# Kernel tuning notes

Hardware: AMD Instinct MI355X
Metric: run time of the kernel (lower is better)

Reference implementation:

```python
"""Hybrid decoder layer (post-norm, DeepNorm residual scaling).

Each layer: one combined input projection of x feeds two causal token mixers and
their sigmoid gates. Mixer A is multi-head latent attention with low-rank
compressed KV and a decoupled rotary key. Mixer B is LongNet-style dilated
sliding-window attention with ALiBi; patterns (128,1),(512,4),(2048,16) are
merged per position using their softmax denominators. Each branch is projected
to D_MODEL, the branches are merged by per-channel sigmoid gates and passed
through one output projection. Then x <- LN(alpha*x + mixer(x)), followed by a
squared-ReLU MLP sublayer x <- LN(alpha*x + mlp(x)).

Inputs: x (BATCH, SEQ, D_MODEL) float32 plus per-layer parameters stacked on a
leading DEPTH axis. Output: (BATCH, SEQ, D_MODEL).
"""
import jax, jax.numpy as jnp
from jax import lax

D_MODEL = 1024
BATCH = 16
SEQ = 2048
DEPTH = 1

MLA_HEADS = 8
MLA_NOPE = 64
MLA_ROPE = 32
MLA_V = 64
Q_LORA = 384
KV_LORA = 256
ROPE_THETA = 10000.0
MLA_QK = MLA_NOPE + MLA_ROPE
MLA_WIDTH = MLA_HEADS * MLA_V

DIL_HEADS = 8
DIL_HEAD_DIM = 64
DIL_PATTERNS = ((128, 1), (512, 4), (2048, 16))
DIL_WIDTH = DIL_HEADS * DIL_HEAD_DIM

BLOCK = 128
N_BRANCH = 2
D_FF = 4 * D_MODEL
LN_EPS = 1e-5
RMS_EPS = 1e-6
NEG = -1e30
ALPHA = (2 * DEPTH) ** 0.25
BETA = (8 * DEPTH) ** -0.25

SPLITS = (Q_LORA,
          Q_LORA + KV_LORA,
          Q_LORA + KV_LORA + MLA_ROPE,
          Q_LORA + KV_LORA + MLA_ROPE + 3 * DIL_WIDTH)
IN_WIDTH = Q_LORA + KV_LORA + MLA_ROPE + 3 * DIL_WIDTH + N_BRANCH * D_MODEL


def layer_norm(x, g, b):
    xf = x.astype(jnp.float32)
    mu = jnp.mean(xf, axis=-1, keepdims=True)
    var = jnp.mean(jnp.square(xf - mu), axis=-1, keepdims=True)
    y = (xf - mu) * lax.rsqrt(var + LN_EPS) * g.astype(jnp.float32) + b.astype(jnp.float32)
    return y.astype(x.dtype)


def rms_norm(x, g):
    xf = x.astype(jnp.float32)
    y = xf * lax.rsqrt(jnp.mean(jnp.square(xf), axis=-1, keepdims=True) + RMS_EPS)
    return (y * g.astype(jnp.float32)).astype(x.dtype)


def apply_rope(t, pos):
    half = t.shape[-1] // 2
    inv = jnp.power(ROPE_THETA, -jnp.arange(half, dtype=jnp.float32) / half)
    ang = pos.astype(jnp.float32)[:, None] * inv[None, :]
    cos = jnp.cos(ang)[None, :, None, :]
    sin = jnp.sin(ang)[None, :, None, :]
    tf = t.astype(jnp.float32)
    t1, t2 = tf[..., :half], tf[..., half:]
    return jnp.concatenate([t1 * cos - t2 * sin, t1 * sin + t2 * cos], axis=-1).astype(t.dtype)


def alibi_slopes(n):
    return jnp.asarray([2.0 ** (-8.0 * (i + 1) / n) for i in range(n)], dtype=jnp.float32)


def mla_attention(q_a, kv_a, k_r, g_q_a, w_uq, g_kv_a, w_ukv):
    B, S, _ = q_a.shape
    pos = jnp.arange(S)
    q = (rms_norm(q_a, g_q_a) @ w_uq).reshape(B, S, MLA_HEADS, MLA_QK)
    q = jnp.concatenate([q[..., :MLA_NOPE], apply_rope(q[..., MLA_NOPE:], pos)], axis=-1)
    kv = (rms_norm(kv_a, g_kv_a) @ w_ukv).reshape(B, S, MLA_HEADS, MLA_NOPE + MLA_V)
    k_rope = apply_rope(k_r[:, :, None, :], pos)
    k = jnp.concatenate([kv[..., :MLA_NOPE],
                         jnp.broadcast_to(k_rope, (B, S, MLA_HEADS, MLA_ROPE))], axis=-1)
    v = kv[..., MLA_NOPE:]
    scale = MLA_QK ** -0.5
    nb = S // BLOCK
    q_blocks = q.reshape(B, nb, BLOCK, MLA_HEADS, MLA_QK).transpose(1, 0, 2, 3, 4)
    kpos = jnp.arange(S)

    def one_block(args):
        qb, i = args
        s = jnp.einsum('bqhd,bkhd->bhqk', qb, k).astype(jnp.float32) * scale
        qpos = i * BLOCK + jnp.arange(BLOCK)
        s = jnp.where((kpos[None, :] <= qpos[:, None])[None, None], s, NEG)
        p = jax.nn.softmax(s, axis=-1).astype(v.dtype)
        return jnp.einsum('bhqk,bkhd->bqhd', p, v)

    o = lax.map(one_block, (q_blocks, jnp.arange(nb)))
    return o.transpose(1, 0, 2, 3, 4).reshape(B, S, MLA_WIDTH)


def dilated_pattern(q, k, v, window, dilation, slopes):
    B, S, H, Dh = q.shape
    L = S // dilation
    J = window // dilation
    C = min(BLOCK, L)
    nb = -(-L // C)
    Lp = nb * C

    def to_classes(t):
        t = t.reshape(B, L, dilation, H, Dh).transpose(0, 2, 1, 3, 4)
        t = jnp.pad(t, ((0, 0), (0, 0), (0, Lp - L), (0, 0), (0, 0)))
        return t.reshape(B, dilation, nb, C, H, Dh)

    def with_prev(t):
        prev = jnp.pad(t, ((0, 0), (0, 0), (1, 0), (0, 0), (0, 0), (0, 0)))[:, :, :-1]
        return jnp.concatenate([prev, t], axis=3)

    def from_classes(t):
        X = t.shape[-1]
        t = t.reshape(B, dilation, Lp, H, X)[:, :, :L]
        return t.transpose(0, 2, 1, 3, 4).reshape(B, S, H, X)

    qc = to_classes(q)
    kc = with_prev(to_classes(k))
    vc = with_prev(to_classes(v))
    s = jnp.einsum('brnqhd,brnkhd->brnhqk', qc, kc).astype(jnp.float32) * (Dh ** -0.5)
    qi = jnp.arange(C)[:, None] + C
    ki = jnp.arange(2 * C)[None, :]
    dist = qi - ki
    valid = (dist >= 0) & (dist <= J)
    key_exists = (jnp.arange(nb)[:, None] > 0) | (jnp.arange(2 * C)[None, :] >= C)
    mask = valid[None] & key_exists[:, None, :]
    bias = -slopes[:, None, None] * (dilation * dist).astype(jnp.float32)[None]
    s = jnp.where(mask[None, None, :, None], s + bias, NEG)
    m = jnp.max(s, axis=-1)
    p = jnp.exp(s - m[..., None])
    den = jnp.sum(p, axis=-1)
    o = jnp.einsum('brnhqk,brnkhd->brnqhd', p, vc.astype(jnp.float32))
    den_t = den.transpose(0, 1, 2, 4, 3)[..., None]
    m_t = m.transpose(0, 1, 2, 4, 3)[..., None]
    return from_classes(o / den_t), from_classes(m_t), from_classes(den_t)


def dilated_attention(q, k, v):
    slopes = alibi_slopes(DIL_HEADS)
    res = [dilated_pattern(q, k, v, w, d, slopes) for (w, d) in DIL_PATTERNS]
    m_all = res[0][1]
    for r in res[1:]:
        m_all = jnp.maximum(m_all, r[1])
    num = 0.0
    tot = 0.0
    for o, m, den in res:
        wgt = den * jnp.exp(m - m_all)
        num = num + wgt * o
        tot = tot + wgt
    return (num / tot).astype(q.dtype)


def hybrid_layer(x, w_in, b_gate, g_q_a, w_uq, g_kv_a, w_ukv, w_o_mla, w_o_dil,
                 w_out, ln1_g, ln1_b, w_ff1, w_ff2, ln2_g, ln2_b):
    B, S, D = x.shape
    proj = x @ w_in
    q_a, kv_a, k_r, qkv_d, gates = jnp.split(proj, SPLITS, axis=-1)
    y_a = mla_attention(q_a, kv_a, k_r, g_q_a, w_uq, g_kv_a, w_ukv) @ w_o_mla
    qkv_d = qkv_d.reshape(B, S, 3, DIL_HEADS, DIL_HEAD_DIM)
    o_b = dilated_attention(qkv_d[:, :, 0], qkv_d[:, :, 1], qkv_d[:, :, 2])
    y_b = o_b.reshape(B, S, DIL_WIDTH) @ w_o_dil
    g = jax.nn.sigmoid(gates.reshape(B, S, N_BRANCH, D) + b_gate)
    mixed = (g[:, :, 0] * y_a + g[:, :, 1] * y_b) @ w_out
    h = layer_norm(ALPHA * x + mixed, ln1_g, ln1_b)
    f = jnp.square(jax.nn.relu(h @ w_ff1)) @ w_ff2
    return layer_norm(ALPHA * h + f, ln2_g, ln2_b)


def setup_inputs(seed: int = 0) -> dict:
    key = jax.random.key(seed)
    ks = jax.random.split(key, 20)
    f32 = jnp.float32

    def nrm(k, shape, fan_in, scale=1.0):
        return jax.random.normal(k, shape, f32) * (fan_in ** -0.5) * scale

    def gain(k, shape):
        return 1.0 + 0.02 * jax.random.normal(k, shape, f32)

    def small(k, shape):
        return 0.02 * jax.random.normal(k, shape, f32)

    L_ = DEPTH
    return {
        'x': jax.random.normal(ks[0], (BATCH, SEQ, D_MODEL), f32),
        'w_in': nrm(ks[1], (L_, D_MODEL, IN_WIDTH), D_MODEL),
        'b_gate': small(ks[2], (L_, N_BRANCH, D_MODEL)),
        'g_q_a': gain(ks[3], (L_, Q_LORA)),
        'w_uq': nrm(ks[4], (L_, Q_LORA, MLA_HEADS * MLA_QK), Q_LORA),
        'g_kv_a': gain(ks[5], (L_, KV_LORA)),
        'w_ukv': nrm(ks[6], (L_, KV_LORA, MLA_HEADS * (MLA_NOPE + MLA_V)), KV_LORA),
        'w_o_mla': nrm(ks[7], (L_, MLA_WIDTH, D_MODEL), MLA_WIDTH, BETA),
        'w_o_dil': nrm(ks[8], (L_, DIL_WIDTH, D_MODEL), DIL_WIDTH, BETA),
        'w_out': nrm(ks[9], (L_, D_MODEL, D_MODEL), D_MODEL, BETA),
        'ln1_g': gain(ks[10], (L_, D_MODEL)),
        'ln1_b': small(ks[11], (L_, D_MODEL)),
        'w_ff1': nrm(ks[12], (L_, D_MODEL, D_FF), D_MODEL, BETA),
        'w_ff2': nrm(ks[13], (L_, D_FF, D_MODEL), D_FF, BETA),
        'ln2_g': gain(ks[14], (L_, D_MODEL)),
        'ln2_b': small(ks[15], (L_, D_MODEL)),
    }


def reference(x, w_in, b_gate, g_q_a, w_uq, g_kv_a, w_ukv, w_o_mla, w_o_dil,
              w_out, ln1_g, ln1_b, w_ff1, w_ff2, ln2_g, ln2_b):
    for l in range(DEPTH):
        x = hybrid_layer(x, w_in[l], b_gate[l], g_q_a[l], w_uq[l], g_kv_a[l], w_ukv[l],
                         w_o_mla[l], w_o_dil[l], w_out[l], ln1_g[l], ln1_b[l],
                         w_ff1[l], w_ff2[l], ln2_g[l], ln2_b[l])
    return x
```

## Files before the change

kernel.hip:

```cpp
#include <hip/hip_runtime.h>
#include <hip/hip_cooperative_groups.h>
#include <cstdio>
#include <cstdint>
namespace cg = cooperative_groups;

#define LAS __attribute__((address_space(3)))
typedef unsigned short bf16_t;
typedef float f32x4 __attribute__((ext_vector_type(4)));
typedef unsigned u32x4 __attribute__((ext_vector_type(4)));
typedef unsigned u32x2 __attribute__((ext_vector_type(2)));

constexpr int BATCH = 16, SEQ = 2048, DM = 1024, M = BATCH * SEQ;
constexpr int NH = 8;
constexpr int QLORA = 384, KVLORA = 256, ROPE = 32, NOPE = 64, VD = 64, QK = 96;
constexpr int NIN = 4352;
constexpr int PSW = 768, QKVDW = 1536, GATEW = 2048;
constexpr int DFF = 4096;
constexpr float LN_EPS = 1e-5f, RMS_EPS = 1e-6f;
constexpr float ALPHA = 1.189207115002721f;
constexpr float LOG2E = 1.4426950408889634f;
constexpr float QSCALE = 0.10206207261596577f * LOG2E;

constexpr size_t MiB = 1u << 20;
constexpr size_t WS_WIN = 2 * MiB;
constexpr size_t WS_WUQ = 11 * MiB;
constexpr size_t WS_WUKV = 12 * MiB;
constexpr size_t WS_WOAB = 13 * MiB;
constexpr size_t WS_WOUT = 15 * MiB;
constexpr size_t WS_WFF1 = 17 * MiB;
constexpr size_t WS_WFF2 = 25 * MiB;
constexpr size_t WS_ROPE = 33 * MiB;
constexpr size_t WS_SUMSQ = 33 * MiB + 512 * 1024;
constexpr size_t WS_PS = 34 * MiB;
constexpr size_t WS_QKVD = 82 * MiB;
constexpr size_t WS_GATES = 178 * MiB;
constexpr size_t WS_XB = 306 * MiB;
constexpr size_t WS_KV = 370 * MiB;
constexpr size_t WS_OAB = 434 * MiB;
constexpr size_t WS_KR = 498 * MiB;
constexpr size_t WS_HID = 34 * MiB;
constexpr size_t WS_END = 500 * MiB;

__device__ __forceinline__ float bf2f(bf16_t v) { return __uint_as_float((unsigned)v << 16); }
__device__ __forceinline__ unsigned f2bf(float f) { unsigned u = __float_as_uint(f); return (u + 0x7fffu + ((u >> 16) & 1u)) >> 16; }
__device__ __forceinline__ unsigned pk2(float lo, float hi) { return f2bf(lo) | (f2bf(hi) << 16); }
__device__ __forceinline__ float lo16(unsigned u) { return __uint_as_float(u << 16); }
__device__ __forceinline__ float hi16(unsigned u) { return __uint_as_float(u & 0xffff0000u); }
__device__ __forceinline__ float wave_sum(float v) {
#pragma unroll
    for (int o = 1; o < 64; o <<= 1) v += __shfl_xor(v, o);
    return v;
}

struct Args { const float* in[16]; float* out; unsigned char* ws; int ph_lo, ph_hi; };

struct Ctx {
    int tid, lane, wave, gw, ngw; long gt, ngt;
    const float *x, *w_in, *b_gate, *g_q_a, *w_uq, *g_kv_a, *w_ukv, *w_o_mla, *w_o_dil, *w_out, *ln1_g, *ln1_b, *w_ff1, *w_ff2, *ln2_g, *ln2_b;
    float* out; unsigned char* ws;
    bf16_t *WIN, *WUQ, *WUKV, *WOAB, *WOUT, *WFF1, *WFF2, *PS, *QKVD, *GATES, *XB, *Q, *MIXIN, *KV, *T, *HB, *OAB, *KR, *HID;
    float* ROPET; float* SUMSQ;
};

__device__ __forceinline__ void transpose_item(const float* W, int Nsrc, int src_n0, const float* kscale, bf16_t* WT, int K, int dst_n0, int k0, LAS float* scr, int lane) {
#pragma unroll 8
    for (int i = 0; i < 32; ++i) {
        const int kk = 2 * i + (lane >> 5);
        float v = 0.f;
        if (src_n0 >= 0) { v = W[(size_t)(k0 + kk) * Nsrc + src_n0 + (lane & 31)]; if (kscale) v *= kscale[k0 + kk]; }
        scr[kk * 33 + (lane & 31)] = v;
    }
    asm volatile("s_waitcnt lgkmcnt(0)" ::: "memory");
    const int c = lane & 7;
#pragma unroll
    for (int j = 0; j < 4; ++j) {
        const int n = (lane >> 3) + 8 * j; const LAS float* s = scr + (8 * c) * 33 + n;
        u32x4 o; o.x = pk2(s[0 * 33], s[1 * 33]); o.y = pk2(s[2 * 33], s[3 * 33]); o.z = pk2(s[4 * 33], s[5 * 33]); o.w = pk2(s[6 * 33], s[7 * 33]);
        *(u32x4*)(WT + (size_t)(dst_n0 + n) * K + k0 + 8 * c) = o;
    }
    asm volatile("s_waitcnt lgkmcnt(0)" ::: "memory");
}
__device__ __forceinline__ bool tr_matrix(int& r, const float* W, int K, int Nsrc, int Ndst, bool in_map, const float* kscale, bf16_t* WT, int dst_row_off, LAS float* scr, int lane) {
    const int nblk = Ndst / 32, items = (K / 64) * nblk;
    if (r >= items) { r -= items; return false; }
    const int kb = r / nblk, nb = r % nblk, n0 = nb * 32;
    int src = n0;
    if (in_map) src = (n0 < 672) ? n0 : (n0 < 768 ? -1 : n0 - 96);
    transpose_item(W, Nsrc, src, kscale, WT, K, dst_row_off + n0, kb * 64, scr, lane);
    return true;
}
__device__ __forceinline__ void p0_prologue(Ctx& C, LAS unsigned char* lds) {
    LAS float* scr = (LAS float*)(lds + C.wave * 16384);
    constexpr int NITEMS = 16 * 136 + 6 * 24 + 4 * 32 + 8 * 32 + 8 * 32 + 16 * 32 + 16 * 128 + 64 * 32;
    for (int it = C.gw; it < NITEMS; it += C.ngw) {
        int r = it;
        if (tr_matrix(r, C.w_in, 1024, 4256, NIN, true, nullptr, C.WIN, 0, scr, C.lane)) continue;
        if (tr_matrix(r, C.w_uq, QLORA, 768, 768, false, C.g_q_a, C.WUQ, 0, scr, C.lane)) continue;
        if (tr_matrix(r, C.w_ukv, KVLORA, 1024, 1024, false, C.g_kv_a, C.WUKV, 0, scr, C.lane)) continue;
        if (tr_matrix(r, C.w_o_mla, 512, 1024, 1024, false, nullptr, C.WOAB, 0, scr, C.lane)) continue;
        if (tr_matrix(r, C.w_o_dil, 512, 1024, 1024, false, nullptr, C.WOAB, 1024, scr, C.lane)) continue;
        if (tr_matrix(r, C.w_out, 1024, 1024, 1024, false, nullptr, C.WOUT, 0, scr, C.lane)) continue;
        if (tr_matrix(r, C.w_ff1, 1024, 4096, 4096, false, nullptr, C.WFF1, 0, scr, C.lane)) continue;
        tr_matrix(r, C.w_ff2, 4096, 1024, 1024, false, nullptr, C.WFF2, 0, scr, C.lane);
    }
    {
        const f32x4* xs = (const f32x4*)C.x; u32x2* xd = (u32x2*)C.XB; const long n4 = (long)M * DM / 4;
        for (long i = C.gt; i < n4; i += C.ngt) { const f32x4 v = xs[i]; u32x2 o; o.x = pk2(v.x, v.y); o.y = pk2(v.z, v.w); xd[i] = o; }
    }
    for (long i = C.gt; i < SEQ * 16; i += C.ngt) {
        const int pos = (int)(i >> 4), j = (int)(i & 15);
        const float inv = powf(10000.0f, -(float)j / 16.0f); const float ang = (float)pos * inv;
        C.ROPET[2 * i] = cosf(ang); C.ROPET[2 * i + 1] = sinf(ang);
    }
    for (long i = C.gt; i < (long)M * 2; i += C.ngt) C.SUMSQ[i] = 0.f;
}

template <class F> __device__ __forceinline__ void naive_gemm(Ctx& C, const bf16_t* A, int lda, const bf16_t* Bt, int ldb, int Mr, int N, int K, F epi) {
    const int n4 = N / 4; const long total = (long)Mr * n4;
    for (long idx = C.gt; idx < total; idx += C.ngt) {
        const int m = (int)(idx / n4), n0 = (int)(idx % n4) * 4;
        float a0 = 0.f, a1 = 0.f, a2 = 0.f, a3 = 0.f, ss = 0.f;
        const bf16_t* ar = A + (size_t)m * lda; const bf16_t* br = Bt + (size_t)n0 * ldb;
        for (int k = 0; k < K; k += 8) {
            const u32x4 av = *(const u32x4*)(ar + k);
            const u32x4 b0 = *(const u32x4*)(br + k), b1 = *(const u32x4*)(br + ldb + k), b2 = *(const u32x4*)(br + 2 * ldb + k), b3 = *(const u32x4*)(br + 3 * ldb + k);
#pragma unroll
            for (int e = 0; e < 4; ++e) {
                const float al = lo16(av[e]), ah = hi16(av[e]);
                ss += al * al + ah * ah;
                a0 += al * lo16(b0[e]) + ah * hi16(b0[e]); a1 += al * lo16(b1[e]) + ah * hi16(b1[e]);
                a2 += al * lo16(b2[e]) + ah * hi16(b2[e]); a3 += al * lo16(b3[e]) + ah * hi16(b3[e]);
            }
        }
        epi(m, n0, a0, a1, a2, a3, ss);
    }
}
__device__ __forceinline__ float sigmoidf_(float v) { return 1.0f / (1.0f + __expf(-v)); }

__device__ __forceinline__ void p1_naive(Ctx& C) {
    naive_gemm(C, C.XB, DM, C.WIN, DM, M, NIN, DM, [&](int m, int n0, float a0, float a1, float a2, float a3, float) {
        u32x2 o;
        if (n0 < PSW) { o.x = pk2(a0, a1); o.y = pk2(a2, a3); *(u32x2*)(C.PS + (size_t)m * PSW + n0) = o; }
        else if (n0 < PSW + QKVDW) { o.x = pk2(a0, a1); o.y = pk2(a2, a3); *(u32x2*)(C.QKVD + (size_t)m * QKVDW + (n0 - PSW)) = o; }
        else { const int g = n0 - PSW - QKVDW; const f32x4 b = *(const f32x4*)(C.b_gate + g);
            o.x = pk2(sigmoidf_(a0 + b.x), sigmoidf_(a1 + b.y)); o.y = pk2(sigmoidf_(a2 + b.z), sigmoidf_(a3 + b.w)); *(u32x2*)(C.GATES + (size_t)m * GATEW + g) = o; }
    });
}
__device__ __forceinline__ void p2_naive(Ctx& C) {
    naive_gemm(C, C.PS, PSW, C.WUQ, QLORA, M, 768, QLORA, [&](int m, int n0, float a0, float a1, float a2, float a3, float ss) {
        const float rs = rsqrtf(ss * (1.0f / QLORA) + RMS_EPS) * QSCALE;
        u32x2 o; o.x = pk2(a0 * rs, a1 * rs); o.y = pk2(a2 * rs, a3 * rs); *(u32x2*)(C.Q + (size_t)m * 768 + n0) = o;
    });
    naive_gemm(C, C.PS + QLORA, PSW, C.WUKV, KVLORA, M, 1024, KVLORA, [&](int m, int n0, float a0, float a1, float a2, float a3, float ss) {
        const float rs = rsqrtf(ss * (1.0f / KVLORA) + RMS_EPS);
        u32x2 o; o.x = pk2(a0 * rs, a1 * rs); o.y = pk2(a2 * rs, a3 * rs); *(u32x2*)(C.KV + (size_t)m * 1024 + n0) = o;
    });
    for (long idx = C.gt; idx < (long)M * 16; idx += C.ngt) {
        const int m = (int)(idx >> 4), j = (int)(idx & 15), pos = m % SEQ;
        const float c = C.ROPET[2 * (pos * 16 + j)], s = C.ROPET[2 * (pos * 16 + j) + 1];
        const float t1 = bf2f(C.PS[(size_t)m * PSW + 640 + j]), t2 = bf2f(C.PS[(size_t)m * PSW + 656 + j]);
        C.KR[(size_t)m * 32 + j] = (bf16_t)f2bf(t1 * c - t2 * s); C.KR[(size_t)m * 32 + 16 + j] = (bf16_t)f2bf(t1 * s + t2 * c);
    }
}
__device__ __forceinline__ void p2b_naive_qrope(Ctx& C) {
    for (long idx = C.gt; idx < (long)M * NH * 16; idx += C.ngt) {
        const int j = (int)(idx & 15), h = (int)((idx >> 4) & 7), m = (int)(idx >> 7), pos = m % SEQ;
        const float c = C.ROPET[2 * (pos * 16 + j)], s = C.ROPET[2 * (pos * 16 + j) + 1];
        bf16_t* p = C.Q + (size_t)m * 768 + h * 96 + 64 + j;
        const float t1 = bf2f(p[0]), t2 = bf2f(p[16]);
        p[0] = (bf16_t)f2bf(t1 * c - t2 * s); p[16] = (bf16_t)f2bf(t1 * s + t2 * c);
    }
}

__device__ __forceinline__ void p3_naive_mla(Ctx& C) {
    for (long idx = C.gt; idx < (long)BATCH * NH * SEQ; idx += C.ngt) {
        const int q = (int)(idx % SEQ), h = (int)((idx / SEQ) % NH), b = (int)(idx / (SEQ * NH));
        const size_t m = (size_t)b * SEQ + q;
        u32x4 qv[12];
#pragma unroll
        for (int i = 0; i < 12; ++i) qv[i] = *(const u32x4*)(C.Q + m * 768 + h * 96 + i * 8);
        float o[64];
#pragma unroll
        for (int d = 0; d < 64; ++d) o[d] = 0.f;
        float mx = -1e30f, l = 0.f;
        const int kmax = __builtin_amdgcn_readfirstlane(q | 63);
        for (int k = 0; k <= kmax; ++k) {
            const size_t mk = (size_t)b * SEQ + k;
            const bf16_t* kp = C.KV + mk * 1024 + h * 128; const bf16_t* rp = C.KR + mk * 32;
            float s = 0.f;
#pragma unroll
            for (int i = 0; i < 8; ++i) { const u32x4 kv = *(const u32x4*)(kp + i * 8);
#pragma unroll
                for (int e = 0; e < 4; ++e) s += lo16(qv[i][e]) * lo16(kv[e]) + hi16(qv[i][e]) * hi16(kv[e]); }
#pragma unroll
            for (int i = 0; i < 4; ++i) { const u32x4 kv = *(const u32x4*)(rp + i * 8);
#pragma unroll
                for (int e = 0; e < 4; ++e) s += lo16(qv[8 + i][e]) * lo16(kv[e]) + hi16(qv[8 + i][e]) * hi16(kv[e]); }
            if (k <= q) {
                const float mn = fmaxf(mx, s), f = exp2f(mx - mn), p = exp2f(s - mn);
                l = l * f + p; mx = mn;
#pragma unroll
                for (int i = 0; i < 8; ++i) { const u32x4 vv = *(const u32x4*)(kp + 64 + i * 8);
#pragma unroll
                    for (int e = 0; e < 4; ++e) { o[i * 8 + 2 * e] = o[i * 8 + 2 * e] * f + p * lo16(vv[e]); o[i * 8 + 2 * e + 1] = o[i * 8 + 2 * e + 1] * f + p * hi16(vv[e]); } }
            }
        }
        const float il = 1.0f / l;
        bf16_t* op = C.OAB + m * 512 + h * 64;
#pragma unroll
        for (int i = 0; i < 8; ++i) { u32x4 w; w.x = pk2(o[i * 8] * il, o[i * 8 + 1] * il); w.y = pk2(o[i * 8 + 2] * il, o[i * 8 + 3] * il); w.z = pk2(o[i * 8 + 4] * il, o[i * 8 + 5] * il); w.w = pk2(o[i * 8 + 6] * il, o[i * 8 + 7] * il); *(u32x4*)(op + i * 8) = w; }
    }
}
__device__ __forceinline__ void p3_naive_dil(Ctx& C) {
    for (long idx = C.gt; idx < (long)BATCH * NH * SEQ; idx += C.ngt) {
        const int t = (int)(idx % SEQ), h = (int)((idx / SEQ) % NH), b = (int)(idx / (SEQ * NH));
        const size_t m = (size_t)b * SEQ + t;
        const float slope = exp2f(-(float)(h + 1));
        u32x4 qv[8];
#pragma unroll
        for (int i = 0; i < 8; ++i) qv[i] = *(const u32x4*)(C.QKVD + m * QKVDW + h * 64 + i * 8);
        float num[64];
#pragma unroll
        for (int d = 0; d < 64; ++d) num[d] = 0.f;
        float m_all = -1e30f, tot = 0.f;
        for (int p = 0; p < 3; ++p) {
            const int dil = (p == 0) ? 1 : (p == 1 ? 4 : 16);
            float o[64];
#pragma unroll
            for (int d = 0; d < 64; ++d) o[d] = 0.f;
            float mx = -1e30f, l = 0.f;
            for (int j = 0; j <= 128; ++j) {
                const int tk = t - j * dil; if (tk < 0) break;
                const bf16_t* kp = C.QKVD + ((size_t)b * SEQ + tk) * QKVDW + 512 + h * 64;
                float s = 0.f;
#pragma unroll
                for (int i = 0; i < 8; ++i) { const u32x4 kv = *(const u32x4*)(kp + i * 8);
#pragma unroll
                    for (int e = 0; e < 4; ++e) s += lo16(qv[i][e]) * lo16(kv[e]) + hi16(qv[i][e]) * hi16(kv[e]); }
                s = s * 0.125f - slope * (float)(dil * j);
                const float mn = fmaxf(mx, s), f = __expf(mx - mn), pe = __expf(s - mn);
                l = l * f + pe; mx = mn;
#pragma unroll
                for (int i = 0; i < 8; ++i) { const u32x4 vv = *(const u32x4*)(kp + 512 + i * 8);
#pragma unroll
                    for (int e = 0; e < 4; ++e) { o[i * 8 + 2 * e] = o[i * 8 + 2 * e] * f + pe * lo16(vv[e]); o[i * 8 + 2 * e + 1] = o[i * 8 + 2 * e + 1] * f + pe * hi16(vv[e]); } }
            }
            const float mn = fmaxf(m_all, mx), fa = __expf(m_all - mn), fb = __expf(mx - mn);
            tot = tot * fa + l * fb; m_all = mn;
#pragma unroll
            for (int d = 0; d < 64; ++d) num[d] = num[d] * fa + o[d] * fb;
        }
        const float it = 1.0f / tot;
        bf16_t* op = C.OAB + ((size_t)M + m) * 512 + h * 64;
#pragma unroll
        for (int i = 0; i < 8; ++i) { u32x4 w; w.x = pk2(num[i * 8] * it, num[i * 8 + 1] * it); w.y = pk2(num[i * 8 + 2] * it, num[i * 8 + 3] * it); w.z = pk2(num[i * 8 + 4] * it, num[i * 8 + 5] * it); w.w = pk2(num[i * 8 + 6] * it, num[i * 8 + 7] * it); *(u32x4*)(op + i * 8) = w; }
    }
}
__device__ __forceinline__ void p4_naive(Ctx& C) {
    naive_gemm(C, C.OAB, 512, C.WOAB, 512, M, 1024, 512, [&](int m, int n0, float a0, float a1, float a2, float a3, float) {
        const u32x2 g = *(const u32x2*)(C.GATES + (size_t)m * GATEW + n0);
        u32x2 o; o.x = pk2(a0 * lo16(g.x), a1 * hi16(g.x)); o.y = pk2(a2 * lo16(g.y), a3 * hi16(g.y)); *(u32x2*)(C.T + (size_t)m * 1024 + n0) = o;
    });
}
__device__ __forceinline__ void p4b_naive(Ctx& C) {
    naive_gemm(C, C.OAB + (size_t)M * 512, 512, C.WOAB + (size_t)1024 * 512, 512, M, 1024, 512, [&](int m, int n0, float a0, float a1, float a2, float a3, float) {
        const u32x2 g = *(const u32x2*)(C.GATES + (size_t)m * GATEW + 1024 + n0); const u32x2 t = *(const u32x2*)(C.T + (size_t)m * 1024 + n0);
        u32x2 o; o.x = pk2(lo16(t.x) + a0 * lo16(g.x), hi16(t.x) + a1 * hi16(g.x)); o.y = pk2(lo16(t.y) + a2 * lo16(g.y), hi16(t.y) + a3 * hi16(g.y)); *(u32x2*)(C.MIXIN + (size_t)m * 1024 + n0) = o;
    });
}
__device__ __forceinline__ void p5_naive(Ctx& C) {
    naive_gemm(C, C.MIXIN, 1024, C.WOUT, 1024, M, 1024, 1024, [&](int m, int n0, float a0, float a1, float a2, float a3, float) {
        const f32x4 xv = *(const f32x4*)(C.x + (size_t)m * DM + n0);
        *(f32x4*)(C.out + (size_t)m * DM + n0) = (f32x4){ALPHA * xv.x + a0, ALPHA * xv.y + a1, ALPHA * xv.z + a2, ALPHA * xv.w + a3};
    });
}
__device__ __forceinline__ void ln_rows(Ctx& C, const float* g, const float* bta, bf16_t* hb) {
    for (int m = C.gw; m < M; m += C.ngw) {
        f32x4* xr = (f32x4*)(C.out + (size_t)m * DM) + C.lane;
        f32x4 v[4]; float s = 0.f;
#pragma unroll
        for (int j = 0; j < 4; ++j) { v[j] = xr[64 * j]; s += (v[j].x + v[j].y) + (v[j].z + v[j].w); }
        const float mean = wave_sum(s) * (1.f / DM); float s2 = 0.f;
#pragma unroll
        for (int j = 0; j < 4; ++j) { v[j] = v[j] - mean; s2 += (v[j].x * v[j].x + v[j].y * v[j].y) + (v[j].z * v[j].z + v[j].w * v[j].w); }
        const float rstd = rsqrtf(wave_sum(s2) * (1.f / DM) + LN_EPS);
#pragma unroll
        for (int j = 0; j < 4; ++j) {
            const f32x4 gg = ((const f32x4*)g)[C.lane + 64 * j], bb = ((const f32x4*)bta)[C.lane + 64 * j];
            const f32x4 o = v[j] * rstd * gg + bb; xr[64 * j] = o;
            if (hb) { u32x2 w; w.x = pk2(o.x, o.y); w.y = pk2(o.z, o.w); ((u32x2*)(hb + (size_t)m * DM))[C.lane + 64 * j] = w; }
        }
    }
}
__device__ __forceinline__ void p7_naive(Ctx& C) {
    naive_gemm(C, C.HB, DM, C.WFF1, DM, M, DFF, DM, [&](int m, int n0, float a0, float a1, float a2, float a3, float) {
        a0 = fmaxf(a0, 0.f); a1 = fmaxf(a1, 0.f); a2 = fmaxf(a2, 0.f); a3 = fmaxf(a3, 0.f);
        u32x2 o; o.x = pk2(a0 * a0, a1 * a1); o.y = pk2(a2 * a2, a3 * a3); *(u32x2*)(C.HID + (size_t)m * DFF + n0) = o;
    });
}
__device__ __forceinline__ void p8_naive(Ctx& C) {
    naive_gemm(C, C.HID, DFF, C.WFF2, DFF, M, DM, DFF, [&](int m, int n0, float a0, float a1, float a2, float a3, float) {
        f32x4* p = (f32x4*)(C.out + (size_t)m * DM + n0); const f32x4 hv = *p;
        *p = (f32x4){ALPHA * hv.x + a0, ALPHA * hv.y + a1, ALPHA * hv.z + a2, ALPHA * hv.w + a3};
    });
}

namespace pg8 {
typedef short bf16x8 __attribute__((ext_vector_type(8)));
constexpr int BM = 256, BK = 64, HALF = 128, HTB = HALF * BK * 2, STAGE_BYTES = 8 * HTB, NXCD = 8, WGM = 8;
__host__ __device__ __forceinline__ int lds_byte(int r, int c) { const int st = (r >> 4) * 2 + (c >> 5), rr = r & 15, cc = c & 31, ob = rr * 64 + cc * 2; return st * 1024 + (ob ^ (((ob >> 9) & 1) << 5)); }
__host__ __device__ __forceinline__ void stage_rc(int b, int& R, int& C) { const int st = b / 1024, sb = b % 1024, swz = sb ^ (((sb >> 9) & 1) << 5); R = (st >> 1) * 16 + swz / 64; C = (st & 1) * 32 + (swz % 64) / 2; }
__host__ __device__ __forceinline__ int perm32(int rho) { const int n = rho >> 4, i = rho & 15; return 8 * (i >> 2) + 4 * n + (i & 3); }
struct Unit { int pm, pn; };
struct Gemm { const bf16_t* A; const bf16_t* Bt; int K, lda, ldb; };
__device__ __forceinline__ void swz_tile(int L, int nM, int nN, Unit& u) {
    const int nwg = nM * nN; int wgid = L;
    { const int q = nwg / NXCD, r = nwg % NXCD, xcd = wgid % NXCD, off = wgid / NXCD; wgid = (xcd < r ? xcd * (q + 1) : r * (q + 1) + (xcd - r) * q) + off; }
    const int nig = WGM * nN, gid = wgid / nig, fm = gid * WGM, gsz = (nM - fm) < WGM ? (nM - fm) : WGM;
    u.pm = fm + ((wgid % nig) % gsz); u.pn = (wgid % nig) / gsz;
}
struct StaticOrder {
    int nM, nN, nwg, G, c;
    __device__ void init(int Mr, int N, int G_, int c_) { nM = Mr / BM; nN = N / BM; nwg = nM * nN; G = G_; c = c_; }
    __device__ bool next(int i, Unit& u) const { const long L = (long)i * G + c; if (L >= nwg) return false; swz_tile((int)L, nM, nN, u); return true; }
};
struct PairOrder {
    int nM, nN, nwg, G, c;
    __device__ void init(int Mr, int N, int G_, int c_) { nM = Mr / BM; nN = N / BM; nwg = nM * nN; G = G_; c = c_; }
    __device__ bool next(int i, Unit& u) const { const long L = (long)(i >> 1) * G + c; if (L >= nwg) return false; swz_tile((int)L, nM, nN, u); if (i & 1) { u.pm += nM; u.pn += nN; } return true; }
};
__device__ __forceinline__ unsigned cvt_pk_bf16(float lo, float hi) { unsigned r; asm volatile("v_cvt_pk_bf16_f32 %0, %1, %2" : "=v"(r) : "v"(lo), "v"(hi)); return r; }

template <class Epi, class Sched, bool ALIGN_EPI>
__device__ __forceinline__ void gemm_phase(LAS unsigned char* lds, const Gemm g, const Sched& S, const Epi& E) {
    const int tid = threadIdx.x, wid = __builtin_amdgcn_readfirstlane(tid >> 6), lane = tid & 63, wr = wid >> 2, wc = wid & 3, fr = lane & 15, fq = lane >> 4;
    const int K = g.K, nt = K / BK;
    unsigned voffA[2], voffB[2];
#pragma unroll
    for (int i = 0; i < 2; ++i) { int R, C; stage_rc(tid * 16 + i * 8192, R, C); const int Rb = Epi::PERM ? ((R & ~31) + perm32(R & 31)) : R;
        voffA[i] = (unsigned)(R * g.lda + C) * 2u; voffB[i] = (unsigned)(Rb * g.ldb + C) * 2u; }
    const size_t kstep = (size_t)(BK * 2);
    const size_t hstepA = (size_t)HALF * g.lda * 2, hstepB = (size_t)HALF * g.ldb * 2;
    const size_t tstepA = 2 * hstepA, tstepB = 2 * hstepB;
    const unsigned ldsw = (unsigned)wid * 1024u;
    const int aoff = lds_byte(wr * 64 + fr, fq * 8), boff = lds_byte(wc * 32 + fr, fq * 8);
#define PG8_SA(b, h) (((b) * 2 + (h)) * HTB)
#define PG8_SB(b, h) ((4 + (b) * 2 + (h)) * HTB)
#define PG8_STAGE(bufoff, gbase, voff) do { _Pragma("unroll") for (int _i = 0; _i < 2; ++_i) \
        __builtin_amdgcn_global_load_lds((const unsigned*)((const char*)(gbase) + (voff)[_i]), (LAS unsigned*)(lds + (bufoff) + ldsw + _i * 8192), 16, 0, 0); } while (0)
#define PG8_LDA(dst, b, h) do { _Pragma("unroll") for (int m = 0; m < 4; ++m) _Pragma("unroll") for (int k = 0; k < 2; ++k) dst[m][k] = *(const LAS bf16x8*)(lds + PG8_SA(b, h) + aoff + m * 2048 + k * 1024); } while (0)
#define PG8_LDB(dst, b, h) do { _Pragma("unroll") for (int n = 0; n < 2; ++n) _Pragma("unroll") for (int k = 0; k < 2; ++k) dst[n][k] = *(const LAS bf16x8*)(lds + PG8_SB(b, h) + boff + n * 2048 + k * 1024); } while (0)
#define PG8_MMA(ai, bj, At, Bt) do { __builtin_amdgcn_s_setprio(1); _Pragma("unroll") for (int m = 0; m < 4; ++m) _Pragma("unroll") for (int n = 0; n < 2; ++n) _Pragma("unroll") for (int k = 0; k < 2; ++k) \
        acc[ai][bj][m][n] = __builtin_amdgcn_mfma_f32_16x16x32_bf16(Bt[n][k], At[m][k], acc[ai][bj][m][n], 0, 0, 0); __builtin_amdgcn_s_setprio(0); } while (0)
#define PG8_WAIT_V(n) asm volatile("s_waitcnt vmcnt(" #n ")" ::: "memory")
#define PG8_WAIT_L(n) asm volatile("s_waitcnt lgkmcnt(" #n ")" ::: "memory")
#define PG8_BAR __builtin_amdgcn_s_barrier()
#define PG8_SCHED __builtin_amdgcn_sched_barrier(0)
    Unit cur, nxt; int ui = 0;
    if (!S.next(0, cur)) return;
    f32x4 acc[2][2][4][2];
#pragma unroll
    for (int a = 0; a < 2; ++a)
#pragma unroll
        for (int b = 0; b < 2; ++b)
#pragma unroll
            for (int m = 0; m < 4; ++m)
#pragma unroll
                for (int n = 0; n < 2; ++n) acc[a][b][m][n] = (f32x4){0.f, 0.f, 0.f, 0.f};
    bf16x8 At[4][2], B0[2][2], B1[2][2];
    const char* cA = (const char*)g.A + (size_t)cur.pm * tstepA; const char* cB = (const char*)g.Bt + (size_t)cur.pn * tstepB;
    PG8_STAGE(PG8_SB(0, 0), cB, voffB); PG8_STAGE(PG8_SB(0, 1), cB + hstepB, voffB); PG8_STAGE(PG8_SA(0, 0), cA, voffA); PG8_STAGE(PG8_SA(0, 1), cA + hstepA, voffA);
    if (wr == 1) PG8_BAR;
    PG8_WAIT_V(2); PG8_BAR;
    PG8_STAGE(PG8_SB(1, 0), cB + kstep, voffB); PG8_STAGE(PG8_SA(1, 0), cA + kstep, voffA); PG8_STAGE(PG8_SB(1, 1), cB + hstepB + kstep, voffB);
    PG8_WAIT_V(6); PG8_BAR;
    for (;;) {
        const bool has_next = S.next(ui + 1, nxt);
        const char* nA = has_next ? (const char*)g.A + (size_t)nxt.pm * tstepA : cA; const char* nB = has_next ? (const char*)g.Bt + (size_t)nxt.pn * tstepB : cB;
#pragma nounroll
        for (int t = 0; t < nt; t += 2) {
            const bool last = (t == nt - 2);
            const char* a1 = cA + (size_t)(t + 1) * kstep;
            const char* a2 = last ? nA : cA + (size_t)(t + 2) * kstep; const char* b2 = last ? nB : cB + (size_t)(t + 2) * kstep;
            const char* a3 = a2 + kstep; const char* b3 = b2 + kstep;
            PG8_LDB(B0, 0, 0); PG8_LDB(B1, 0, 1); PG8_SCHED; PG8_LDA(At, 0, 0); PG8_STAGE(PG8_SA(1, 1), a1 + hstepA, voffA);
            PG8_WAIT_V(8); PG8_WAIT_L(0); PG8_BAR; PG8_MMA(0, 0, At, B0); PG8_MMA(0, 1, At, B1); PG8_BAR; PG8_SCHED;
            PG8_LDA(At, 0, 1); PG8_STAGE(PG8_SB(0, 0), b2, voffB); PG8_STAGE(PG8_SB(0, 1), b2 + hstepB, voffB); PG8_STAGE(PG8_SA(0, 0), a2, voffA);
            PG8_WAIT_V(8); PG8_WAIT_L(0); PG8_BAR; PG8_MMA(1, 0, At, B0); PG8_MMA(1, 1, At, B1); PG8_BAR; PG8_SCHED;
            PG8_LDB(B0, 1, 0); PG8_LDB(B1, 1, 1); PG8_SCHED; PG8_LDA(At, 1, 0); PG8_STAGE(PG8_SA(0, 1), a2 + hstepA, voffA);
            PG8_WAIT_V(8); PG8_WAIT_L(0); PG8_BAR; PG8_MMA(0, 0, At, B0); PG8_MMA(0, 1, At, B1); PG8_BAR; PG8_SCHED;
            PG8_LDA(At, 1, 1); PG8_STAGE(PG8_SB(1, 0), b3, voffB); PG8_STAGE(PG8_SB(1, 1), b3 + hstepB, voffB); PG8_STAGE(PG8_SA(1, 0), a3, voffA);
            PG8_WAIT_V(8); PG8_WAIT_L(0); PG8_BAR; PG8_MMA(1, 0, At, B0); PG8_MMA(1, 1, At, B1); PG8_BAR; PG8_SCHED;
        }
        if constexpr (ALIGN_EPI) { if (wr == 0) PG8_BAR; }
        E(acc, cur, wr, wc, fr, fq);
        if (!has_next) break;
#pragma unroll
        for (int a = 0; a < 2; ++a)
#pragma unroll
            for (int b = 0; b < 2; ++b)
#pragma unroll
                for (int m = 0; m < 4; ++m)
#pragma unroll
                    for (int n = 0; n < 2; ++n) acc[a][b][m][n] = (f32x4){0.f, 0.f, 0.f, 0.f};
        cur = nxt; cA = nA; cB = nB; ++ui;
        if constexpr (ALIGN_EPI) { if (wr == 1) PG8_BAR; }
    }
    PG8_WAIT_V(0);
    if constexpr (!ALIGN_EPI) { if (wr == 0) PG8_BAR; }
    PG8_BAR;
#undef PG8_SA
#undef PG8_SB
#undef PG8_STAGE
#undef PG8_LDA
#undef PG8_LDB
#undef PG8_MMA
#undef PG8_WAIT_V
#undef PG8_WAIT_L
#undef PG8_BAR
#undef PG8_SCHED
}

typedef f32x4 AccT[2][2][4][2];
__device__ __forceinline__ float sigm(float v) { return __builtin_amdgcn_rcpf(1.0f + __builtin_amdgcn_exp2f(-LOG2E * v)); }
__device__ __forceinline__ u32x4 pack8(const f32x4 v0, const f32x4 v1) { u32x4 w; w.x = cvt_pk_bf16(v0[0], v0[1]); w.y = cvt_pk_bf16(v0[2], v0[3]); w.z = cvt_pk_bf16(v1[0], v1[1]); w.w = cvt_pk_bf16(v1[2], v1[3]); return w; }

struct EpiIn {
    static constexpr bool PERM = true;
    bf16_t *PS, *QKVD, *GATES; const float* b_gate; float* SUMSQ;
    __device__ __forceinline__ void operator()(const AccT& acc, const Unit& u, int wr, int wc, int fr, int fq) const {
        const int row0 = u.pm * BM + wr * 64 + fr;
        int kind, ldc, colt; bf16_t* base;
        if (u.pn < 3) { kind = 0; base = PS; ldc = PSW; colt = u.pn * BM; } else if (u.pn < 9) { kind = 1; base = QKVD; ldc = QKVDW; colt = (u.pn - 3) * BM; } else { kind = 2; base = GATES; ldc = GATEW; colt = (u.pn - 9) * BM; }
        const int col0 = colt + wc * 32 + 8 * fq;
        f32x4 bv[2][2];
#pragma unroll
        for (int bj = 0; bj < 2; ++bj)
#pragma unroll
            for (int n = 0; n < 2; ++n) bv[bj][n] = (kind == 2) ? *(const f32x4*)(b_gate + col0 + bj * HALF + 4 * n) : (f32x4){0.f, 0.f, 0.f, 0.f};
#pragma unroll
        for (int ai = 0; ai < 2; ++ai)
#pragma unroll
            for (int m = 0; m < 4; ++m) { const int row = row0 + ai * HALF + m * 16; bf16_t* rowp = base + (size_t)row * ldc + col0;
#pragma unroll
                for (int bj = 0; bj < 2; ++bj) { f32x4 v0 = acc[ai][bj][m][0], v1 = acc[ai][bj][m][1];
                    if (kind == 2) { v0 += bv[bj][0]; v1 += bv[bj][1];
#pragma unroll
                        for (int e = 0; e < 4; ++e) { v0[e] = sigm(v0[e]); v1[e] = sigm(v1[e]); } }
                    *(u32x4*)(rowp + bj * HALF) = pack8(v0, v1);
                    if (kind == 0) {
                        float ss = (v0[0] * v0[0] + v0[1] * v0[1]) + (v0[2] * v0[2] + v0[3] * v0[3]) + (v1[0] * v1[0] + v1[1] * v1[1]) + (v1[2] * v1[2] + v1[3] * v1[3]);
                        ss += __shfl_xor(ss, 16); ss += __shfl_xor(ss, 32);
                        const int t = (u.pn == 0) ? 0 : (u.pn == 1 ? bj : (bj == 0 ? 1 : -1));
                        if (fq == 0 && t >= 0) atomicAdd(SUMSQ + (size_t)row * 2 + t, ss);
                    } } }
    }
};
struct EpiQ {
    static constexpr bool PERM = false;
    bf16_t* Q; const float* SUMSQ; const float* ROPET;
    __device__ __forceinline__ void operator()(const AccT& acc, const Unit& u, int wr, int wc, int fr, int fq) const {
        const int row0 = u.pm * BM + wr * 64 + fr;
#pragma unroll
        for (int ai = 0; ai < 2; ++ai)
#pragma unroll
            for (int m = 0; m < 4; ++m) { const int row = row0 + ai * HALF + m * 16; const int pos = row & (SEQ - 1);
                const float rs = rsqrtf(SUMSQ[(size_t)row * 2] * (1.0f / QLORA) + RMS_EPS) * QSCALE;
#pragma unroll
                for (int bj = 0; bj < 2; ++bj) { const int g32 = u.pn * 8 + bj * 4 + wc; const bool rope = (g32 % 3) == 2;
                    f32x4 v0 = acc[ai][bj][m][0] * rs, v1 = acc[ai][bj][m][1] * rs;
                    if (rope) { const f32x4 c0 = *(const f32x4*)(ROPET + (size_t)(pos * 16 + 4 * fq) * 2), c1 = *(const f32x4*)(ROPET + (size_t)(pos * 16 + 4 * fq) * 2 + 4);
                        const float cs[4] = {c0[0], c0[2], c1[0], c1[2]}, sn[4] = {c0[1], c0[3], c1[1], c1[3]};
                        f32x4 o0, o1;
#pragma unroll
                        for (int e = 0; e < 4; ++e) { o0[e] = v0[e] * cs[e] - v1[e] * sn[e]; o1[e] = v0[e] * sn[e] + v1[e] * cs[e]; }
                        v0 = o0; v1 = o1; }
                    bf16_t* p = Q + (size_t)row * 768 + u.pn * BM + bj * HALF + wc * 32 + 4 * fq;
                    u32x2 w0, w1; w0.x = cvt_pk_bf16(v0[0], v0[1]); w0.y = cvt_pk_bf16(v0[2], v0[3]); w1.x = cvt_pk_bf16(v1[0], v1[1]); w1.y = cvt_pk_bf16(v1[2], v1[3]);
                    *(u32x2*)p = w0; *(u32x2*)(p + 16) = w1; }
                asm volatile("" ::: "memory"); __builtin_amdgcn_sched_barrier(0); }
    }
};
struct EpiKV {
    static constexpr bool PERM = true;
    bf16_t* KV; const float* SUMSQ;
    __device__ __forceinline__ void operator()(const AccT& acc, const Unit& u, int wr, int wc, int fr, int fq) const {
        const int row0 = u.pm * BM + wr * 64 + fr, col0 = u.pn * BM + wc * 32 + 8 * fq;
#pragma unroll
        for (int ai = 0; ai < 2; ++ai)
#pragma unroll
            for (int m = 0; m < 4; ++m) { const int row = row0 + ai * HALF + m * 16;
                const float rs = rsqrtf(SUMSQ[(size_t)row * 2 + 1] * (1.0f / KVLORA) + RMS_EPS);
#pragma unroll
                for (int bj = 0; bj < 2; ++bj) *(u32x4*)(KV + (size_t)row * 1024 + col0 + bj * HALF) = pack8(acc[ai][bj][m][0] * rs, acc[ai][bj][m][1] * rs);
                asm volatile("" ::: "memory"); }
    }
};
struct EpiMix {
    static constexpr bool PERM = true;
    const bf16_t* GATES; bf16_t* T; bf16_t* MIXIN;
    __device__ __forceinline__ void operator()(const AccT& acc, const Unit& u, int wr, int wc, int fr, int fq) const {
        const bool second = u.pm >= 128; const int pm = second ? u.pm - 128 : u.pm, pn = second ? u.pn - 4 : u.pn;
        const int row0 = pm * BM + wr * 64 + fr, col0 = pn * BM + wc * 32 + 8 * fq;
#pragma unroll
        for (int ai = 0; ai < 2; ++ai)
#pragma unroll
            for (int m = 0; m < 4; ++m) { const int row = row0 + ai * HALF + m * 16;
#pragma unroll
                for (int bj = 0; bj < 2; ++bj) { const int col = col0 + bj * HALF;
                    const u32x4 g = *(const u32x4*)(GATES + (size_t)row * GATEW + (second ? 1024 : 0) + col);
                    f32x4 v0 = acc[ai][bj][m][0], v1 = acc[ai][bj][m][1];
                    v0[0] *= lo16(g.x); v0[1] *= hi16(g.x); v0[2] *= lo16(g.y); v0[3] *= hi16(g.y); v1[0] *= lo16(g.z); v1[1] *= hi16(g.z); v1[2] *= lo16(g.w); v1[3] *= hi16(g.w);
                    if (second) { const u32x4 t = *(const u32x4*)(T + (size_t)row * 1024 + col);
                        v0[0] += lo16(t.x); v0[1] += hi16(t.x); v0[2] += lo16(t.y); v0[3] += hi16(t.y); v1[0] += lo16(t.z); v1[1] += hi16(t.z); v1[2] += lo16(t.w); v1[3] += hi16(t.w);
                        *(u32x4*)(MIXIN + (size_t)row * 1024 + col) = pack8(v0, v1); }
                    else *(u32x4*)(T + (size_t)row * 1024 + col) = pack8(v0, v1); } }
    }
};
struct EpiRes {
    static constexpr bool PERM = false;
    const float* base; float* out;
    __device__ __forceinline__ void operator()(const AccT& acc, const Unit& u, int wr, int wc, int fr, int fq) const {
        const int row0 = u.pm * BM + wr * 64 + fr, col0 = u.pn * BM + wc * 32 + 4 * fq;
#pragma unroll
        for (int ai = 0; ai < 2; ++ai)
#pragma unroll
            for (int m = 0; m < 4; ++m) { const size_t off = (size_t)(row0 + ai * HALF + m * 16) * DM + col0;
#pragma unroll
                for (int bj = 0; bj < 2; ++bj)
#pragma unroll
                    for (int n = 0; n < 2; ++n) { const f32x4 bs = *(const f32x4*)(base + off + bj * HALF + n * 16); *(f32x4*)(out + off + bj * HALF + n * 16) = bs * ALPHA + acc[ai][bj][m][n]; } }
    }
};
struct EpiSqRelu {
    static constexpr bool PERM = true;
    bf16_t* H;
    __device__ __forceinline__ void operator()(const AccT& acc, const Unit& u, int wr, int wc, int fr, int fq) const {
        const int row0 = u.pm * BM + wr * 64 + fr, col0 = u.pn * BM + wc * 32 + 8 * fq;
#pragma unroll
        for (int ai = 0; ai < 2; ++ai)
#pragma unroll
            for (int m = 0; m < 4; ++m) { bf16_t* rowp = H + (size_t)(row0 + ai * HALF + m * 16) * DFF + col0;
#pragma unroll
                for (int bj = 0; bj < 2; ++bj) { f32x4 v0 = acc[ai][bj][m][0], v1 = acc[ai][bj][m][1];
#pragma unroll
                    for (int e = 0; e < 4; ++e) { const float a = fmaxf(v0[e], 0.f), b = fmaxf(v1[e], 0.f); v0[e] = a * a; v1[e] = b * b; }
                    *(u32x4*)(rowp + bj * HALF) = pack8(v0, v1); } }
    }
};
}

namespace fa {
typedef short bf16x8 __attribute__((ext_vector_type(8)));
typedef short s16x4 __attribute__((ext_vector_type(4)));
typedef short v4i16_t __attribute__((ext_vector_type(4)));
typedef float f32x16 __attribute__((ext_vector_type(16)));
constexpr int VBUF = 4096;
__device__ __forceinline__ s16x4 vtr(LAS const unsigned char* p) { return __builtin_bit_cast(s16x4, __builtin_amdgcn_ds_read_tr16_b64_v4i16((LAS v4i16_t*)p)); }
__device__ __forceinline__ unsigned cvtpk(float lo, float hi) { unsigned r; asm volatile("v_cvt_pk_bf16_f32 %0, %1, %2" : "=v"(r) : "v"(lo), "v"(hi)); return r; }
struct State { f32x16 o0, o1; float m, l; };
__device__ __forceinline__ void st_init(State& st) { st.o0 = f32x16{}; st.o1 = f32x16{}; st.m = -1e30f; st.l = 0.f; }
__device__ __forceinline__ void v_store(LAS unsigned char* vb, const u32x4 (&vr)[4], int lane) {
#pragma unroll
    for (int i = 0; i < 4; ++i) { const int key = (i * 64 + lane) >> 3, c = lane & 7; *(LAS u32x4*)(vb + (c >> 2) * 2048 + key * 64 + (c & 3) * 16) = vr[i]; }
}
__device__ __forceinline__ void softmax_pv(State& st, f32x16& t, LAS const unsigned char* vb, int lane) {
    float mx = fmaxf(fmaxf(t[0], t[1]), fmaxf(t[2], t[3]));
#pragma unroll
    for (int r = 4; r < 16; r += 4) mx = fmaxf(mx, fmaxf(fmaxf(t[r], t[r + 1]), fmaxf(t[r + 2], t[r + 3])));
    mx = fmaxf(mx, __shfl_xor(mx, 32));
    const float mn = fmaxf(st.m, mx);
    if (__any(mn > st.m)) { const float sc = __builtin_amdgcn_exp2f(st.m - mn); st.l *= sc; st.o0 *= sc; st.o1 *= sc; st.m = mn; }
    float sum = 0.f;
#pragma unroll
    for (int r = 0; r < 16; ++r) { t[r] = __builtin_amdgcn_exp2f(t[r] - mn); sum += t[r]; }
    st.l += sum;
    u32x4 w0, w1;
    w0.x = cvtpk(t[0], t[1]); w0.y = cvtpk(t[2], t[3]); w0.z = cvtpk(t[4], t[5]); w0.w = cvtpk(t[6], t[7]);
    w1.x = cvtpk(t[8], t[9]); w1.y = cvtpk(t[10], t[11]); w1.z = cvtpk(t[12], t[13]); w1.w = cvtpk(t[14], t[15]);
    const bf16x8 pf0 = __builtin_bit_cast(bf16x8, w0), pf1 = __builtin_bit_cast(bf16x8, w1);
    LAS const unsigned char* vp = vb + (4 * (lane >> 5) + ((lane & 15) >> 2)) * 64 + (16 * ((lane >> 4) & 1) + 4 * (lane & 3)) * 2;
#define FA_VF(d0, s) ([&]() { const s16x4 a = vtr(vp + (d0) * 2048 + (s) * 1024), b = vtr(vp + (d0) * 2048 + (s) * 1024 + 512); return (bf16x8){a[0], a[1], a[2], a[3], b[0], b[1], b[2], b[3]}; }())
    const bf16x8 v00 = FA_VF(0, 0), v01 = FA_VF(0, 1), v10 = FA_VF(1, 0), v11 = FA_VF(1, 1);
#undef FA_VF
    st.o0 = __builtin_amdgcn_mfma_f32_32x32x16_bf16(v00, pf0, st.o0, 0, 0, 0);
    st.o1 = __builtin_amdgcn_mfma_f32_32x32x16_bf16(v10, pf0, st.o1, 0, 0, 0);
    st.o0 = __builtin_amdgcn_mfma_f32_32x32x16_bf16(v01, pf1, st.o0, 0, 0, 0);
    st.o1 = __builtin_amdgcn_mfma_f32_32x32x16_bf16(v11, pf1, st.o1, 0, 0, 0);
}
__device__ __forceinline__ void o_store(State& st, bf16_t* orow, int lane) {
    const float lt = st.l + __shfl_xor(st.l, 32); const float il = 1.0f / lt; const int hi = lane >> 5;
#pragma unroll
    for (int rr = 0; rr < 4; ++rr) {
        u32x2 a, b; a.x = cvtpk(st.o0[4 * rr] * il, st.o0[4 * rr + 1] * il); a.y = cvtpk(st.o0[4 * rr + 2] * il, st.o0[4 * rr + 3] * il);
        b.x = cvtpk(st.o1[4 * rr] * il, st.o1[4 * rr + 1] * il); b.y = cvtpk(st.o1[4 * rr + 2] * il, st.o1[4 * rr + 3] * il);
        *(u32x2*)(orow + 8 * rr + 4 * hi) = a; *(u32x2*)(orow + 32 + 8 * rr + 4 * hi) = b;
    }
}
__device__ __forceinline__ void mla_item(const bf16_t* Q, const bf16_t* KV, const bf16_t* KR, bf16_t* O, int b, int h, int qt, LAS unsigned char* vl, int lane) {
    const int r32 = lane & 31, hi = lane >> 5;
    const size_t mq = (size_t)b * SEQ + 32 * qt + r32;
    bf16x8 qf[6];
#pragma unroll
    for (int ds = 0; ds < 6; ++ds) qf[ds] = *(const bf16x8*)(Q + mq * 768 + h * 96 + 16 * ds + 8 * hi);
    State st; st_init(st);
    bf16x8 kn[6]; u32x4 vr[4];
#define MLA_LOAD(kt) do { const size_t mk_ = (size_t)b * SEQ + 32 * (kt) + r32; \
        _Pragma("unroll") for (int ds = 0; ds < 4; ++ds) kn[ds] = *(const bf16x8*)(KV + mk_ * 1024 + h * 128 + 16 * ds + 8 * hi); \
        _Pragma("unroll") for (int e = 0; e < 2; ++e) kn[4 + e] = *(const bf16x8*)(KR + mk_ * 32 + 16 * e + 8 * hi); \
        _Pragma("unroll") for (int i = 0; i < 4; ++i) vr[i] = *(const u32x4*)(KV + ((size_t)b * SEQ + 32 * (kt) + ((i * 64 + lane) >> 3)) * 1024 + h * 128 + 64 + (lane & 7) * 8); } while (0)
    MLA_LOAD(0);
    v_store(vl, vr, lane);
    for (int kt = 0; kt <= qt; ++kt) {
        bf16x8 kf[6];
#pragma unroll
        for (int ds = 0; ds < 6; ++ds) kf[ds] = kn[ds];
        if (kt < qt) MLA_LOAD(kt + 1);
        f32x16 s = f32x16{};
#pragma unroll
        for (int ds = 0; ds < 6; ++ds) s = __builtin_amdgcn_mfma_f32_32x32x16_bf16(kf[ds], qf[ds], s, 0, 0, 0);
        if (kt == qt) {
#pragma unroll
            for (int r = 0; r < 16; ++r) { const int key = (r & 3) + 8 * (r >> 2) + 4 * hi; if (key > r32) s[r] = -INFINITY; }
        }
        asm volatile("" ::: "memory");
        softmax_pv(st, s, vl + (kt & 1) * VBUF, lane);
        asm volatile("" ::: "memory");
        if (kt < qt) v_store(vl + ((kt + 1) & 1) * VBUF, vr, lane);
    }
#undef MLA_LOAD
    o_store(st, O + mq * 512 + h * 64, lane);
}
__device__ __forceinline__ void dil_item(const bf16_t* QKVD, bf16_t* O, int b, int h, int r, int pb, LAS unsigned char* vl, int lane) {
    const int r32 = lane & 31, hi = lane >> 5;
    const size_t mq = (size_t)b * SEQ + 4 * (32 * pb + r32) + r;
    bf16x8 qf[4];
#pragma unroll
    for (int ds = 0; ds < 4; ++ds) qf[ds] = *(const bf16x8*)(QKVD + mq * QKVDW + h * 64 + 16 * ds + 8 * hi);
    const float slope2 = __builtin_amdgcn_exp2f(-(float)(h + 1)) * LOG2E;
    constexpr float C1 = 0.125f * LOG2E;
    State st; st_init(st);
    const int nt = (pb + 1) + (pb >= 1 ? 6 : 3);
    bf16x8 kn[4]; u32x4 vr[4];
#define DIL_TILE(t, rho, kb) do { if ((t) <= pb) { rho = r; kb = (t); } else { const int u_ = (t) - (pb + 1); if (pb >= 1) { rho = (r + 1 + (u_ >> 1)) & 3; kb = pb - 1 + (u_ & 1); } else { rho = (r + 1 + u_) & 3; kb = 0; } } } while (0)
#define DIL_LOAD(rho, kb) do { const size_t mk_ = (size_t)b * SEQ + 4 * (32 * (kb) + r32) + (rho); \
        _Pragma("unroll") for (int ds = 0; ds < 4; ++ds) kn[ds] = *(const bf16x8*)(QKVD + mk_ * QKVDW + 512 + h * 64 + 16 * ds + 8 * hi); \
        _Pragma("unroll") for (int i = 0; i < 4; ++i) vr[i] = *(const u32x4*)(QKVD + ((size_t)b * SEQ + 4 * (32 * (kb) + ((i * 64 + lane) >> 3)) + (rho)) * QKVDW + 1024 + h * 64 + (lane & 7) * 8); } while (0)
    int rho, kb; DIL_TILE(0, rho, kb);
    DIL_LOAD(rho, kb);
    v_store(vl, vr, lane);
    for (int t = 0; t < nt; ++t) {
        bf16x8 kf[4];
#pragma unroll
        for (int ds = 0; ds < 4; ++ds) kf[ds] = kn[ds];
        const int dbase = 128 * (pb - kb) + (r - rho);
        int rho2 = 0, kb2 = 0;
        if (t + 1 < nt) { DIL_TILE(t + 1, rho2, kb2); DIL_LOAD(rho2, kb2); }
        f32x16 s = f32x16{};
#pragma unroll
        for (int ds = 0; ds < 4; ++ds) s = __builtin_amdgcn_mfma_f32_32x32x16_bf16(kf[ds], qf[ds], s, 0, 0, 0);
        const int dl = dbase + 4 * r32 - 16 * hi;
#pragma unroll
        for (int rg = 0; rg < 16; ++rg) {
            const int d = dl - 4 * ((rg & 3) + 8 * (rg >> 2));
            const int w = (d <= 128 ? 1 : 0) + (((d & 3) == 0 && d <= 512) ? 1 : 0) + ((d & 15) == 0 ? 1 : 0);
            const float lw = (d < 0 || w == 0) ? -INFINITY : (w == 1 ? 0.f : (w == 2 ? 1.f : 1.5849625007f));
            s[rg] = s[rg] * C1 - slope2 * (float)d + lw;
        }
        asm volatile("" ::: "memory");
        softmax_pv(st, s, vl + (t & 1) * VBUF, lane);
        asm volatile("" ::: "memory");
        if (t + 1 < nt) v_store(vl + ((t + 1) & 1) * VBUF, vr, lane);
        rho = rho2; kb = kb2;
    }
#undef DIL_TILE
#undef DIL_LOAD
    o_store(st, O + ((size_t)M + mq) * 512 + h * 64, lane);
}
}
__device__ __forceinline__ void p3_fast_mla_only(Ctx& C, LAS unsigned char* lds) {
    LAS unsigned char* vl = lds + C.wave * (2 * fa::VBUF);
    for (int pid = C.gw; pid < BATCH * NH * 32; pid += C.ngw) {
        const int bh = pid >> 5, sidx = pid & 31;
        fa::mla_item(C.Q, C.KV, C.KR, C.OAB, bh >> 3, bh & 7, 63 - sidx, vl, C.lane);
        fa::mla_item(C.Q, C.KV, C.KR, C.OAB, bh >> 3, bh & 7, sidx, vl, C.lane);
    }
}
__device__ __forceinline__ void p3_fast_dil_only(Ctx& C, LAS unsigned char* lds) {
    LAS unsigned char* vl = lds + C.wave * (2 * fa::VBUF);
    for (int pid = C.gw; pid < BATCH * NH * 32; pid += C.ngw) {
        const int bh = pid >> 5, r = (pid >> 3) & 3, sidx = pid & 7;
        fa::dil_item(C.QKVD, C.OAB, bh >> 3, bh & 7, r, 15 - sidx, vl, C.lane);
        fa::dil_item(C.QKVD, C.OAB, bh >> 3, bh & 7, r, sidx, vl, C.lane);
    }
}
__device__ __forceinline__ void p3_fast(Ctx& C, LAS unsigned char* lds) {
    LAS unsigned char* vl = lds + C.wave * (2 * fa::VBUF);
    for (int pid = C.gw; pid < BATCH * NH * 32; pid += C.ngw) {
        const int bh = pid >> 5, sidx = pid & 31;
        fa::mla_item(C.Q, C.KV, C.KR, C.OAB, bh >> 3, bh & 7, 63 - sidx, vl, C.lane);
        fa::mla_item(C.Q, C.KV, C.KR, C.OAB, bh >> 3, bh & 7, sidx, vl, C.lane);
    }
    for (int pid = C.gw; pid < BATCH * NH * 32; pid += C.ngw) {
        const int bh = pid >> 5, r = (pid >> 3) & 3, sidx = pid & 7;
        fa::dil_item(C.QKVD, C.OAB, bh >> 3, bh & 7, r, 15 - sidx, vl, C.lane);
        fa::dil_item(C.QKVD, C.OAB, bh >> 3, bh & 7, r, sidx, vl, C.lane);
    }
}

#ifndef F_IN
#define F_IN 1
#endif
#ifndef F_UP
#define F_UP 1
#endif
#ifndef F_MIX
#define F_MIX 1
#endif
#ifndef F_OUT
#define F_OUT 1
#endif
#ifndef F_FF1
#define F_FF1 1
#endif
#ifndef F_FF2
#define F_FF2 1
#endif
#ifndef F_ATTN
#define F_ATTN 1
#endif
__device__ __forceinline__ void kr_rope(Ctx& C) {
    for (long idx = C.gt; idx < (long)M * 16; idx += C.ngt) {
        const int m = (int)(idx >> 4), j = (int)(idx & 15), pos = m % SEQ;
        const float c = C.ROPET[2 * (pos * 16 + j)], s = C.ROPET[2 * (pos * 16 + j) + 1];
        const float t1 = bf2f(C.PS[(size_t)m * PSW + 640 + j]), t2 = bf2f(C.PS[(size_t)m * PSW + 656 + j]);
        C.KR[(size_t)m * 32 + j] = (bf16_t)f2bf(t1 * c - t2 * s); C.KR[(size_t)m * 32 + 16 + j] = (bf16_t)f2bf(t1 * s + t2 * c);
    }
}

constexpr int NTHREADS = 512;
constexpr int LDS_BYTES = 147456;
constexpr int NPHASES = 12;

__global__ void __launch_bounds__(NTHREADS, 2) fwd_megakernel(Args args) {
    extern __shared__ __attribute__((aligned(16))) unsigned char lds_raw[];
    LAS unsigned char* lds = (LAS unsigned char*)lds_raw;
    cg::grid_group grid = cg::this_grid();
    Ctx C;
    C.tid = threadIdx.x; C.lane = C.tid & 63; C.wave = __builtin_amdgcn_readfirstlane(C.tid >> 6);
    C.gw = blockIdx.x * (NTHREADS / 64) + C.wave; C.ngw = gridDim.x * (NTHREADS / 64);
    C.gt = (long)blockIdx.x * NTHREADS + C.tid; C.ngt = (long)gridDim.x * NTHREADS;
    C.x = args.in[0]; C.w_in = args.in[1]; C.b_gate = args.in[2]; C.g_q_a = args.in[3]; C.w_uq = args.in[4]; C.g_kv_a = args.in[5]; C.w_ukv = args.in[6];
    C.w_o_mla = args.in[7]; C.w_o_dil = args.in[8]; C.w_out = args.in[9]; C.ln1_g = args.in[10]; C.ln1_b = args.in[11]; C.w_ff1 = args.in[12]; C.w_ff2 = args.in[13];
    C.ln2_g = args.in[14]; C.ln2_b = args.in[15]; C.out = args.out; C.ws = args.ws;
    unsigned char* ws = args.ws;
    C.WIN = (bf16_t*)(ws + WS_WIN); C.WUQ = (bf16_t*)(ws + WS_WUQ); C.WUKV = (bf16_t*)(ws + WS_WUKV); C.WOAB = (bf16_t*)(ws + WS_WOAB); C.WOUT = (bf16_t*)(ws + WS_WOUT);
    C.WFF1 = (bf16_t*)(ws + WS_WFF1); C.WFF2 = (bf16_t*)(ws + WS_WFF2); C.ROPET = (float*)(ws + WS_ROPE); C.SUMSQ = (float*)(ws + WS_SUMSQ);
    C.PS = (bf16_t*)(ws + WS_PS); C.QKVD = (bf16_t*)(ws + WS_QKVD); C.GATES = (bf16_t*)(ws + WS_GATES); C.XB = (bf16_t*)(ws + WS_XB); C.Q = C.XB; C.MIXIN = C.XB;
    C.KV = (bf16_t*)(ws + WS_KV); C.T = C.KV; C.HB = C.KV; C.OAB = (bf16_t*)(ws + WS_OAB); C.KR = (bf16_t*)(ws + WS_KR); C.HID = (bf16_t*)(ws + WS_HID);

    const int G = gridDim.x, cu = blockIdx.x;
#define SYNC() grid.sync()
    p0_prologue(C, lds); SYNC();
#if F_IN
    { pg8::Gemm g{C.XB, C.WIN, DM, DM, DM}; pg8::StaticOrder S; S.init(M, NIN, G, cu);
      pg8::EpiIn E{C.PS, C.QKVD, C.GATES, C.b_gate, C.SUMSQ};
      pg8::gemm_phase<pg8::EpiIn, pg8::StaticOrder, true>(lds, g, S, E); }
    SYNC();
#else
    p1_naive(C); SYNC();
#endif
#if F_UP
#ifndef T_NOQ
    { pg8::Gemm g{C.PS, C.WUQ, QLORA, PSW, QLORA}; pg8::StaticOrder S; S.init(M, 768, G, cu);
      pg8::EpiQ E{C.Q, C.SUMSQ, C.ROPET};
      pg8::gemm_phase<pg8::EpiQ, pg8::StaticOrder, true>(lds, g, S, E); }
#endif
#ifndef T_NOKV
    { pg8::Gemm g{C.PS + QLORA, C.WUKV, KVLORA, PSW, KVLORA}; pg8::StaticOrder S; S.init(M, 1024, G, cu);
      pg8::EpiKV E{C.KV, C.SUMSQ};
      pg8::gemm_phase<pg8::EpiKV, pg8::StaticOrder, true>(lds, g, S, E); }
#endif
    kr_rope(C);
    SYNC();
#else
    p2_naive(C); SYNC();
    p2b_naive_qrope(C); SYNC();
#endif
#if F_ATTN == 1
    p3_fast(C, lds);
#elif F_ATTN == 2
    p3_naive_mla(C); p3_fast_dil_only(C, lds);
#elif F_ATTN == 3
    p3_fast_mla_only(C, lds); p3_naive_dil(C);
#else
    p3_naive_mla(C); p3_naive_dil(C);
#endif
    SYNC();
#if F_MIX
    { pg8::Gemm g{C.OAB, C.WOAB, 512, 512, 512}; pg8::PairOrder S; S.init(M, 1024, G, cu);
      pg8::EpiMix E{C.GATES, C.T, C.MIXIN};
      pg8::gemm_phase<pg8::EpiMix, pg8::PairOrder, true>(lds, g, S, E); }
    SYNC();
#else
    p4_naive(C); SYNC();
    p4b_naive(C); SYNC();
#endif
#if F_OUT
    { pg8::Gemm g{C.MIXIN, C.WOUT, DM, DM, DM}; pg8::StaticOrder S; S.init(M, DM, G, cu);
      pg8::EpiRes E{C.x, C.out};
      pg8::gemm_phase<pg8::EpiRes, pg8::StaticOrder, true>(lds, g, S, E); }
    SYNC();
#else
    p5_naive(C); SYNC();
#endif
    ln_rows(C, C.ln1_g, C.ln1_b, C.HB); SYNC();
#if F_FF1
    { pg8::Gemm g{C.HB, C.WFF1, DM, DM, DM}; pg8::StaticOrder S; S.init(M, DFF, G, cu);
      pg8::EpiSqRelu E{C.HID};
      pg8::gemm_phase<pg8::EpiSqRelu, pg8::StaticOrder, true>(lds, g, S, E); }
    SYNC();
#else
    p7_naive(C); SYNC();
#endif
#if F_FF2
    { pg8::Gemm g{C.HID, C.WFF2, DFF, DFF, DFF}; pg8::StaticOrder S; S.init(M, DM, G, cu);
      pg8::EpiRes E{C.out, C.out};
      pg8::gemm_phase<pg8::EpiRes, pg8::StaticOrder, true>(lds, g, S, E); }
    SYNC();
#else
    p8_naive(C); SYNC();
#endif
    ln_rows(C, C.ln2_g, C.ln2_b, nullptr);
#undef SYNC
}

extern "C" void kernel_launch(void* const* d_in, const int* in_sizes, int n_in, void* d_out, int out_size, void* d_ws, size_t ws_size, hipStream_t stream) {
    static int grid = 0;
    if (grid == 0) {
        if (n_in != 16 || in_sizes[0] != M * DM || out_size != M * DM || ws_size < WS_END) {
            fprintf(stderr, "kernel_launch: unexpected shapes: n_in %d in0 %d out %d ws %zu (need >= %zu)\n", n_in, n_in > 0 ? in_sizes[0] : -1, out_size, ws_size, (size_t)WS_END);
            grid = -1; return;
        }
        int dev = 0, cus = 0, per_cu = 0;
        (void)hipGetDevice(&dev);
        (void)hipDeviceGetAttribute(&cus, hipDeviceAttributeMultiprocessorCount, dev);
        (void)hipFuncSetAttribute((const void*)fwd_megakernel, hipFuncAttributeMaxDynamicSharedMemorySize, LDS_BYTES);
        (void)hipOccupancyMaxActiveBlocksPerMultiprocessor(&per_cu, (const void*)fwd_megakernel, NTHREADS, LDS_BYTES);
        if (per_cu < 1) { fprintf(stderr, "kernel_launch: occupancy query returned %d\n", per_cu); per_cu = 1; }
        (void)hipGetLastError();
        grid = cus * per_cu;
    }
    if (grid < 0) return;
    Args a{};
    for (int i = 0; i < 16; ++i) a.in[i] = (const float*)d_in[i];
    a.out = (float*)d_out; a.ws = (unsigned char*)d_ws; a.ph_lo = 0; a.ph_hi = NPHASES;
    void* kargs[] = {&a};
    hipError_t e = hipLaunchCooperativeKernel((const void*)fwd_megakernel, dim3(grid), dim3(NTHREADS), kargs, LDS_BYTES, stream);
    if (e != hipSuccess) fprintf(stderr, "cooperative launch failed: %s (grid %d)\n", hipGetErrorString(e), grid);
}
```

Measured before the change: 1.907 ms.

## Replace cooperative grid.sync with hierarchical per-XCD atomic barrier and restructure epilogues

Swaps grid.sync between phases for a custom two-level barrier: blocks first arrive on a per-XCD counter, then one representative per XCD arrives on a top-level counter. The barrier words are zeroed with a memset before each launch. The GEMM epilogues (Q, KV, Mix, Res) are reworked to issue their global loads in batches before the math, and lane/thread ids are recomputed rather than kept in the context struct. Several F_PROBE timing hooks that duplicate phases are added but stay off by default. The barrier relies on spin-waits with a timeout cap, which adds a risk of hangs or a silent timeout fallback if the XCD counting is wrong.

After: 1.689 ms. 1.13x faster.

```diff
diff --git a/kernel.hip b/kernel.hip
--- a/kernel.hip
+++ b/kernel.hip
@@ -54,8 +54,10 @@
 
 struct Args { const float* in[16]; float* out; unsigned char* ws; int ph_lo, ph_hi; };
 
+__device__ __forceinline__ int lane_id() { int t = threadIdx.x; asm volatile("" : "+v"(t)); return t & 63; }
+__device__ __forceinline__ long gt_id() { return (long)blockIdx.x * 512 + threadIdx.x; }
 struct Ctx {
-    int tid, lane, wave, gw, ngw; long gt, ngt;
+    int wave, gw, ngw; long ngt;
     const float *x, *w_in, *b_gate, *g_q_a, *w_uq, *g_kv_a, *w_ukv, *w_o_mla, *w_o_dil, *w_out, *ln1_g, *ln1_b, *w_ff1, *w_ff2, *ln2_g, *ln2_b;
     float* out; unsigned char* ws;
     bf16_t *WIN, *WUQ, *WUKV, *WOAB, *WOUT, *WFF1, *WFF2, *PS, *QKVD, *GATES, *XB, *Q, *MIXIN, *KV, *T, *HB, *OAB, *KR, *HID;
@@ -94,30 +96,30 @@
     constexpr int NITEMS = 16 * 136 + 6 * 24 + 4 * 32 + 8 * 32 + 8 * 32 + 16 * 32 + 16 * 128 + 64 * 32;
     for (int it = C.gw; it < NITEMS; it += C.ngw) {
         int r = it;
-        if (tr_matrix(r, C.w_in, 1024, 4256, NIN, true, nullptr, C.WIN, 0, scr, C.lane)) continue;
-        if (tr_matrix(r, C.w_uq, QLORA, 768, 768, false, C.g_q_a, C.WUQ, 0, scr, C.lane)) continue;
-        if (tr_matrix(r, C.w_ukv, KVLORA, 1024, 1024, false, C.g_kv_a, C.WUKV, 0, scr, C.lane)) continue;
-        if (tr_matrix(r, C.w_o_mla, 512, 1024, 1024, false, nullptr, C.WOAB, 0, scr, C.lane)) continue;
-        if (tr_matrix(r, C.w_o_dil, 512, 1024, 1024, false, nullptr, C.WOAB, 1024, scr, C.lane)) continue;
-        if (tr_matrix(r, C.w_out, 1024, 1024, 1024, false, nullptr, C.WOUT, 0, scr, C.lane)) continue;
-        if (tr_matrix(r, C.w_ff1, 1024, 4096, 4096, false, nullptr, C.WFF1, 0, scr, C.lane)) continue;
-        tr_matrix(r, C.w_ff2, 4096, 1024, 1024, false, nullptr, C.WFF2, 0, scr, C.lane);
+        if (tr_matrix(r, C.w_in, 1024, 4256, NIN, true, nullptr, C.WIN, 0, scr, lane_id())) continue;
+        if (tr_matrix(r, C.w_uq, QLORA, 768, 768, false, C.g_q_a, C.WUQ, 0, scr, lane_id())) continue;
+        if (tr_matrix(r, C.w_ukv, KVLORA, 1024, 1024, false, C.g_kv_a, C.WUKV, 0, scr, lane_id())) continue;
+        if (tr_matrix(r, C.w_o_mla, 512, 1024, 1024, false, nullptr, C.WOAB, 0, scr, lane_id())) continue;
+        if (tr_matrix(r, C.w_o_dil, 512, 1024, 1024, false, nullptr, C.WOAB, 1024, scr, lane_id())) continue;
+        if (tr_matrix(r, C.w_out, 1024, 1024, 1024, false, nullptr, C.WOUT, 0, scr, lane_id())) continue;
+        if (tr_matrix(r, C.w_ff1, 1024, 4096, 4096, false, nullptr, C.WFF1, 0, scr, lane_id())) continue;
+        tr_matrix(r, C.w_ff2, 4096, 1024, 1024, false, nullptr, C.WFF2, 0, scr, lane_id());
     }
     {
         const f32x4* xs = (const f32x4*)C.x; u32x2* xd = (u32x2*)C.XB; const long n4 = (long)M * DM / 4;
-        for (long i = C.gt; i < n4; i += C.ngt) { const f32x4 v = xs[i]; u32x2 o; o.x = pk2(v.x, v.y); o.y = pk2(v.z, v.w); xd[i] = o; }
-    }
-    for (long i = C.gt; i < SEQ * 16; i += C.ngt) {
+        for (long i = gt_id(); i < n4; i += C.ngt) { const f32x4 v = xs[i]; u32x2 o; o.x = pk2(v.x, v.y); o.y = pk2(v.z, v.w); xd[i] = o; }
+    }
+    for (long i = gt_id(); i < SEQ * 16; i += C.ngt) {
         const int pos = (int)(i >> 4), j = (int)(i & 15);
         const float inv = powf(10000.0f, -(float)j / 16.0f); const float ang = (float)pos * inv;
         C.ROPET[2 * i] = cosf(ang); C.ROPET[2 * i + 1] = sinf(ang);
     }
-    for (long i = C.gt; i < (long)M * 2; i += C.ngt) C.SUMSQ[i] = 0.f;
+    for (long i = gt_id(); i < (long)M * 2; i += C.ngt) C.SUMSQ[i] = 0.f;
 }
 
 template <class F> __device__ __forceinline__ void naive_gemm(Ctx& C, const bf16_t* A, int lda, const bf16_t* Bt, int ldb, int Mr, int N, int K, F epi) {
     const int n4 = N / 4; const long total = (long)Mr * n4;
-    for (long idx = C.gt; idx < total; idx += C.ngt) {
+    for (long idx = gt_id(); idx < total; idx += C.ngt) {
         const int m = (int)(idx / n4), n0 = (int)(idx % n4) * 4;
         float a0 = 0.f, a1 = 0.f, a2 = 0.f, a3 = 0.f, ss = 0.f;
         const bf16_t* ar = A + (size_t)m * lda; const bf16_t* br = Bt + (size_t)n0 * ldb;
@@ -155,7 +157,7 @@
         const float rs = rsqrtf(ss * (1.0f / KVLORA) + RMS_EPS);
         u32x2 o; o.x = pk2(a0 * rs, a1 * rs); o.y = pk2(a2 * rs, a3 * rs); *(u32x2*)(C.KV + (size_t)m * 1024 + n0) = o;
     });
-    for (long idx = C.gt; idx < (long)M * 16; idx += C.ngt) {
+    for (long idx = gt_id(); idx < (long)M * 16; idx += C.ngt) {
         const int m = (int)(idx >> 4), j = (int)(idx & 15), pos = m % SEQ;
         const float c = C.ROPET[2 * (pos * 16 + j)], s = C.ROPET[2 * (pos * 16 + j) + 1];
         const float t1 = bf2f(C.PS[(size_t)m * PSW + 640 + j]), t2 = bf2f(C.PS[(size_t)m * PSW + 656 + j]);
@@ -163,7 +165,7 @@
     }
 }
 __device__ __forceinline__ void p2b_naive_qrope(Ctx& C) {
-    for (long idx = C.gt; idx < (long)M * NH * 16; idx += C.ngt) {
+    for (long idx = gt_id(); idx < (long)M * NH * 16; idx += C.ngt) {
         const int j = (int)(idx & 15), h = (int)((idx >> 4) & 7), m = (int)(idx >> 7), pos = m % SEQ;
         const float c = C.ROPET[2 * (pos * 16 + j)], s = C.ROPET[2 * (pos * 16 + j) + 1];
         bf16_t* p = C.Q + (size_t)m * 768 + h * 96 + 64 + j;
@@ -173,7 +175,7 @@
 }
 
 __device__ __forceinline__ void p3_naive_mla(Ctx& C) {
-    for (long idx = C.gt; idx < (long)BATCH * NH * SEQ; idx += C.ngt) {
+    for (long idx = gt_id(); idx < (long)BATCH * NH * SEQ; idx += C.ngt) {
         const int q = (int)(idx % SEQ), h = (int)((idx / SEQ) % NH), b = (int)(idx / (SEQ * NH));
         const size_t m = (size_t)b * SEQ + q;
         u32x4 qv[12];
@@ -212,7 +214,7 @@
     }
 }
 __device__ __forceinline__ void p3_naive_dil(Ctx& C) {
-    for (long idx = C.gt; idx < (long)BATCH * NH * SEQ; idx += C.ngt) {
+    for (long idx = gt_id(); idx < (long)BATCH * NH * SEQ; idx += C.ngt) {
         const int t = (int)(idx % SEQ), h = (int)((idx / SEQ) % NH), b = (int)(idx / (SEQ * NH));
         const size_t m = (size_t)b * SEQ + t;
         const float slope = exp2f(-(float)(h + 1));
@@ -274,9 +276,9 @@
         *(f32x4*)(C.out + (size_t)m * DM + n0) = (f32x4){ALPHA * xv.x + a0, ALPHA * xv.y + a1, ALPHA * xv.z + a2, ALPHA * xv.w + a3};
     });
 }
-__device__ __forceinline__ void ln_rows(Ctx& C, const float* g, const float* bta, bf16_t* hb) {
+__device__ __forceinline__ void ln_rows(Ctx& C, const float* g, const float* bta, bf16_t* hb, float* dst = nullptr) {
     for (int m = C.gw; m < M; m += C.ngw) {
-        f32x4* xr = (f32x4*)(C.out + (size_t)m * DM) + C.lane;
+        f32x4* xr = (f32x4*)(C.out + (size_t)m * DM) + lane_id(); f32x4* xw = dst ? (f32x4*)(dst + (size_t)m * DM) + lane_id() : xr;
         f32x4 v[4]; float s = 0.f;
 #pragma unroll
         for (int j = 0; j < 4; ++j) { v[j] = xr[64 * j]; s += (v[j].x + v[j].y) + (v[j].z + v[j].w); }
@@ -286,9 +288,9 @@
         const float rstd = rsqrtf(wave_sum(s2) * (1.f / DM) + LN_EPS);
 #pragma unroll
         for (int j = 0; j < 4; ++j) {
-            const f32x4 gg = ((const f32x4*)g)[C.lane + 64 * j], bb = ((const f32x4*)bta)[C.lane + 64 * j];
-            const f32x4 o = v[j] * rstd * gg + bb; xr[64 * j] = o;
-            if (hb) { u32x2 w; w.x = pk2(o.x, o.y); w.y = pk2(o.z, o.w); ((u32x2*)(hb + (size_t)m * DM))[C.lane + 64 * j] = w; }
+            const f32x4 gg = ((const f32x4*)g)[lane_id() + 64 * j], bb = ((const f32x4*)bta)[lane_id() + 64 * j];
+            const f32x4 o = v[j] * rstd * gg + bb; xw[64 * j] = o;
+            if (hb) { u32x2 w; w.x = pk2(o.x, o.y); w.y = pk2(o.z, o.w); ((u32x2*)(hb + (size_t)m * DM))[lane_id() + 64 * j] = w; }
         }
     }
 }
@@ -333,7 +335,8 @@
 
 template <class Epi, class Sched, bool ALIGN_EPI>
 __device__ __forceinline__ void gemm_phase(LAS unsigned char* lds, const Gemm g, const Sched& S, const Epi& E) {
-    const int tid = threadIdx.x, wid = __builtin_amdgcn_readfirstlane(tid >> 6), lane = tid & 63, wr = wid >> 2, wc = wid & 3, fr = lane & 15, fq = lane >> 4;
+    int tid = threadIdx.x; asm volatile("" : "+v"(tid));
+    const int wid = __builtin_amdgcn_readfirstlane(tid >> 6), lane = tid & 63, wr = wid >> 2, wc = wid & 3, fr = lane & 15, fq = lane >> 4;
     const int K = g.K, nt = K / BK;
     unsigned voffA[2], voffB[2];
 #pragma unroll
@@ -427,7 +430,7 @@
 
 struct EpiIn {
     static constexpr bool PERM = true;
-    bf16_t *PS, *QKVD, *GATES; const float* b_gate; float* SUMSQ;
+    bf16_t *PS, *QKVD, *GATES; const float* b_gate; float* SUMSQ; bool do_ss;
     __device__ __forceinline__ void operator()(const AccT& acc, const Unit& u, int wr, int wc, int fr, int fq) const {
         const int row0 = u.pm * BM + wr * 64 + fr;
         int kind, ldc, colt; bf16_t* base;
@@ -452,48 +455,57 @@
                         float ss = (v0[0] * v0[0] + v0[1] * v0[1]) + (v0[2] * v0[2] + v0[3] * v0[3]) + (v1[0] * v1[0] + v1[1] * v1[1]) + (v1[2] * v1[2] + v1[3] * v1[3]);
                         ss += __shfl_xor(ss, 16); ss += __shfl_xor(ss, 32);
                         const int t = (u.pn == 0) ? 0 : (u.pn == 1 ? bj : (bj == 0 ? 1 : -1));
-                        if (fq == 0 && t >= 0) atomicAdd(SUMSQ + (size_t)row * 2 + t, ss);
+                        if (fq == 0 && t >= 0 && do_ss) atomicAdd(SUMSQ + (size_t)row * 2 + t, ss);
                     } } }
     }
 };
 struct EpiQ {
     static constexpr bool PERM = false;
-    bf16_t* Q; const float* SUMSQ; const float* ROPET;
+    bf16_t* __restrict__ Q; const float* __restrict__ SUMSQ; const float* __restrict__ ROPET;
     __device__ __forceinline__ void operator()(const AccT& acc, const Unit& u, int wr, int wc, int fr, int fq) const {
         const int row0 = u.pm * BM + wr * 64 + fr;
-#pragma unroll
-        for (int ai = 0; ai < 2; ++ai)
+        const bool rope0 = ((u.pn * 8 + wc) % 3) == 2, rope1 = ((u.pn * 8 + 4 + wc) % 3) == 2;
+#pragma unroll
+        for (int ai = 0; ai < 2; ++ai) {
+            float rs[4]; f32x4 c0[4], c1[4];
 #pragma unroll
             for (int m = 0; m < 4; ++m) { const int row = row0 + ai * HALF + m * 16; const int pos = row & (SEQ - 1);
-                const float rs = rsqrtf(SUMSQ[(size_t)row * 2] * (1.0f / QLORA) + RMS_EPS) * QSCALE;
-#pragma unroll
-                for (int bj = 0; bj < 2; ++bj) { const int g32 = u.pn * 8 + bj * 4 + wc; const bool rope = (g32 % 3) == 2;
-                    f32x4 v0 = acc[ai][bj][m][0] * rs, v1 = acc[ai][bj][m][1] * rs;
-                    if (rope) { const f32x4 c0 = *(const f32x4*)(ROPET + (size_t)(pos * 16 + 4 * fq) * 2), c1 = *(const f32x4*)(ROPET + (size_t)(pos * 16 + 4 * fq) * 2 + 4);
-                        const float cs[4] = {c0[0], c0[2], c1[0], c1[2]}, sn[4] = {c0[1], c0[3], c1[1], c1[3]};
-                        f32x4 o0, o1;
+                rs[m] = SUMSQ[(size_t)row * 2];
+                c0[m] = *(const f32x4*)(ROPET + (size_t)(pos * 16 + 4 * fq) * 2); c1[m] = *(const f32x4*)(ROPET + (size_t)(pos * 16 + 4 * fq) * 2 + 4); }
+#pragma unroll
+            for (int m = 0; m < 4; ++m) { const int row = row0 + ai * HALF + m * 16;
+                const float r = rsqrtf(rs[m] * (1.0f / QLORA) + RMS_EPS) * QSCALE;
+                const float cs[4] = {c0[m][0], c0[m][2], c1[m][0], c1[m][2]}, sn[4] = {c0[m][1], c0[m][3], c1[m][1], c1[m][3]};
+#pragma unroll
+                for (int bj = 0; bj < 2; ++bj) { const bool rope = bj ? rope1 : rope0;
+                    f32x4 v0 = acc[ai][bj][m][0] * r, v1 = acc[ai][bj][m][1] * r;
+                    if (rope) { f32x4 o0, o1;
 #pragma unroll
                         for (int e = 0; e < 4; ++e) { o0[e] = v0[e] * cs[e] - v1[e] * sn[e]; o1[e] = v0[e] * sn[e] + v1[e] * cs[e]; }
                         v0 = o0; v1 = o1; }
                     bf16_t* p = Q + (size_t)row * 768 + u.pn * BM + bj * HALF + wc * 32 + 4 * fq;
                     u32x2 w0, w1; w0.x = cvt_pk_bf16(v0[0], v0[1]); w0.y = cvt_pk_bf16(v0[2], v0[3]); w1.x = cvt_pk_bf16(v1[0], v1[1]); w1.y = cvt_pk_bf16(v1[2], v1[3]);
-                    *(u32x2*)p = w0; *(u32x2*)(p + 16) = w1; }
-                asm volatile("" ::: "memory"); __builtin_amdgcn_sched_barrier(0); }
+                    *(u32x2*)p = w0; *(u32x2*)(p + 16) = w1; } }
+        }
     }
 };
 struct EpiKV {
     static constexpr bool PERM = true;
-    bf16_t* KV; const float* SUMSQ;
+    bf16_t* __restrict__ KV; const float* __restrict__ SUMSQ;
     __device__ __forceinline__ void operator()(const AccT& acc, const Unit& u, int wr, int wc, int fr, int fq) const {
         const int row0 = u.pm * BM + wr * 64 + fr, col0 = u.pn * BM + wc * 32 + 8 * fq;
+        float rs[2][4];
 #pragma unroll
         for (int ai = 0; ai < 2; ++ai)
 #pragma unroll
+            for (int m = 0; m < 4; ++m) rs[ai][m] = SUMSQ[(size_t)(row0 + ai * HALF + m * 16) * 2 + 1];
+#pragma unroll
+        for (int ai = 0; ai < 2; ++ai)
+#pragma unroll
             for (int m = 0; m < 4; ++m) { const int row = row0 + ai * HALF + m * 16;
-                const float rs = rsqrtf(SUMSQ[(size_t)row * 2 + 1] * (1.0f / KVLORA) + RMS_EPS);
-#pragma unroll
-                for (int bj = 0; bj < 2; ++bj) *(u32x4*)(KV + (size_t)row * 1024 + col0 + bj * HALF) = pack8(acc[ai][bj][m][0] * rs, acc[ai][bj][m][1] * rs);
-                asm volatile("" ::: "memory"); }
+                const float r = rsqrtf(rs[ai][m] * (1.0f / KVLORA) + RMS_EPS);
+#pragma unroll
+                for (int bj = 0; bj < 2; ++bj) *(u32x4*)(KV + (size_t)row * 1024 + col0 + bj * HALF) = pack8(acc[ai][bj][m][0] * r, acc[ai][bj][m][1] * r); }
     }
 };
 struct EpiMix {
@@ -505,16 +517,26 @@
 #pragma unroll
         for (int ai = 0; ai < 2; ++ai)
 #pragma unroll
-            for (int m = 0; m < 4; ++m) { const int row = row0 + ai * HALF + m * 16;
-#pragma unroll
-                for (int bj = 0; bj < 2; ++bj) { const int col = col0 + bj * HALF;
-                    const u32x4 g = *(const u32x4*)(GATES + (size_t)row * GATEW + (second ? 1024 : 0) + col);
+          for (int mh = 0; mh < 2; ++mh) {
+            u32x4 g[2][2], t[2][2];
+#pragma unroll
+            for (int mm = 0; mm < 2; ++mm)
+#pragma unroll
+                for (int bj = 0; bj < 2; ++bj) { const int row = row0 + ai * HALF + (mh * 2 + mm) * 16, col = col0 + bj * HALF;
+                    g[mm][bj] = *(const u32x4*)(GATES + (size_t)row * GATEW + (second ? 1024 : 0) + col);
+                    t[mm][bj] = second ? *(const u32x4*)(T + (size_t)row * 1024 + col) : (u32x4){0u, 0u, 0u, 0u}; }
+            asm volatile("" ::: "memory");
+#pragma unroll
+            for (int mm = 0; mm < 2; ++mm)
+#pragma unroll
+                for (int bj = 0; bj < 2; ++bj) { const int m = mh * 2 + mm; const int row = row0 + ai * HALF + m * 16, col = col0 + bj * HALF;
+                    const u32x4 gg = g[mm][bj], tt = t[mm][bj];
                     f32x4 v0 = acc[ai][bj][m][0], v1 = acc[ai][bj][m][1];
-                    v0[0] *= lo16(g.x); v0[1] *= hi16(g.x); v0[2] *= lo16(g.y); v0[3] *= hi16(g.y); v1[0] *= lo16(g.z); v1[1] *= hi16(g.z); v1[2] *= lo16(g.w); v1[3] *= hi16(g.w);
-                    if (second) { const u32x4 t = *(const u32x4*)(T + (size_t)row * 1024 + col);
-                        v0[0] += lo16(t.x); v0[1] += hi16(t.x); v0[2] += lo16(t.y); v0[3] += hi16(t.y); v1[0] += lo16(t.z); v1[1] += hi16(t.z); v1[2] += lo16(t.w); v1[3] += hi16(t.w);
-                        *(u32x4*)(MIXIN + (size_t)row * 1024 + col) = pack8(v0, v1); }
-                    else *(u32x4*)(T + (size_t)row * 1024 + col) = pack8(v0, v1); } }
+                    v0[0] = v0[0] * lo16(gg.x) + lo16(tt.x); v0[1] = v0[1] * hi16(gg.x) + hi16(tt.x); v0[2] = v0[2] * lo16(gg.y) + lo16(tt.y); v0[3] = v0[3] * hi16(gg.y) + hi16(tt.y);
+                    v1[0] = v1[0] * lo16(gg.z) + lo16(tt.z); v1[1] = v1[1] * hi16(gg.z) + hi16(tt.z); v1[2] = v1[2] * lo16(gg.w) + lo16(tt.w); v1[3] = v1[3] * hi16(gg.w) + hi16(tt.w);
+                    *(u32x4*)((second ? MIXIN : T) + (size_t)row * 1024 + col) = pack8(v0, v1); }
+            asm volatile("" ::: "memory");
+          }
     }
 };
 struct EpiRes {
@@ -525,11 +547,23 @@
 #pragma unroll
         for (int ai = 0; ai < 2; ++ai)
 #pragma unroll
-            for (int m = 0; m < 4; ++m) { const size_t off = (size_t)(row0 + ai * HALF + m * 16) * DM + col0;
+          for (int mh = 0; mh < 2; ++mh) {
+            f32x4 bs[2][2][2];
+#pragma unroll
+            for (int mm = 0; mm < 2; ++mm) { const size_t off = (size_t)(row0 + ai * HALF + (mh * 2 + mm) * 16) * DM + col0;
 #pragma unroll
                 for (int bj = 0; bj < 2; ++bj)
 #pragma unroll
-                    for (int n = 0; n < 2; ++n) { const f32x4 bs = *(const f32x4*)(base + off + bj * HALF + n * 16); *(f32x4*)(out + off + bj * HALF + n * 16) = bs * ALPHA + acc[ai][bj][m][n]; } }
+                    for (int n = 0; n < 2; ++n) bs[mm][bj][n] = *(const f32x4*)(base + off + bj * HALF + n * 16); }
+            asm volatile("" ::: "memory");
+#pragma unroll
+            for (int mm = 0; mm < 2; ++mm) { const int m = mh * 2 + mm; const size_t off = (size_t)(row0 + ai * HALF + m * 16) * DM + col0;
+#pragma unroll
+                for (int bj = 0; bj < 2; ++bj)
+#pragma unroll
+                    for (int n = 0; n < 2; ++n) *(f32x4*)(out + off + bj * HALF + n * 16) = bs[mm][bj][n] * ALPHA + acc[ai][bj][m][n]; }
+            asm volatile("" ::: "memory");
+          }
     }
 };
 struct EpiSqRelu {
@@ -682,29 +716,29 @@
     LAS unsigned char* vl = lds + C.wave * (2 * fa::VBUF);
     for (int pid = C.gw; pid < BATCH * NH * 32; pid += C.ngw) {
         const int bh = pid >> 5, sidx = pid & 31;
-        fa::mla_item(C.Q, C.KV, C.KR, C.OAB, bh >> 3, bh & 7, 63 - sidx, vl, C.lane);
-        fa::mla_item(C.Q, C.KV, C.KR, C.OAB, bh >> 3, bh & 7, sidx, vl, C.lane);
+        fa::mla_item(C.Q, C.KV, C.KR, C.OAB, bh >> 3, bh & 7, 63 - sidx, vl, lane_id());
+        fa::mla_item(C.Q, C.KV, C.KR, C.OAB, bh >> 3, bh & 7, sidx, vl, lane_id());
     }
 }
 __device__ __forceinline__ void p3_fast_dil_only(Ctx& C, LAS unsigned char* lds) {
     LAS unsigned char* vl = lds + C.wave * (2 * fa::VBUF);
     for (int pid = C.gw; pid < BATCH * NH * 32; pid += C.ngw) {
         const int bh = pid >> 5, r = (pid >> 3) & 3, sidx = pid & 7;
-        fa::dil_item(C.QKVD, C.OAB, bh >> 3, bh & 7, r, 15 - sidx, vl, C.lane);
-        fa::dil_item(C.QKVD, C.OAB, bh >> 3, bh & 7, r, sidx, vl, C.lane);
+        fa::dil_item(C.QKVD, C.OAB, bh >> 3, bh & 7, r, 15 - sidx, vl, lane_id());
+        fa::dil_item(C.QKVD, C.OAB, bh >> 3, bh & 7, r, sidx, vl, lane_id());
     }
 }
 __device__ __forceinline__ void p3_fast(Ctx& C, LAS unsigned char* lds) {
     LAS unsigned char* vl = lds + C.wave * (2 * fa::VBUF);
     for (int pid = C.gw; pid < BATCH * NH * 32; pid += C.ngw) {
         const int bh = pid >> 5, sidx = pid & 31;
-        fa::mla_item(C.Q, C.KV, C.KR, C.OAB, bh >> 3, bh & 7, 63 - sidx, vl, C.lane);
-        fa::mla_item(C.Q, C.KV, C.KR, C.OAB, bh >> 3, bh & 7, sidx, vl, C.lane);
+        fa::mla_item(C.Q, C.KV, C.KR, C.OAB, bh >> 3, bh & 7, 63 - sidx, vl, lane_id());
+        fa::mla_item(C.Q, C.KV, C.KR, C.OAB, bh >> 3, bh & 7, sidx, vl, lane_id());
     }
     for (int pid = C.gw; pid < BATCH * NH * 32; pid += C.ngw) {
         const int bh = pid >> 5, r = (pid >> 3) & 3, sidx = pid & 7;
-        fa::dil_item(C.QKVD, C.OAB, bh >> 3, bh & 7, r, 15 - sidx, vl, C.lane);
-        fa::dil_item(C.QKVD, C.OAB, bh >> 3, bh & 7, r, sidx, vl, C.lane);
+        fa::dil_item(C.QKVD, C.OAB, bh >> 3, bh & 7, r, 15 - sidx, vl, lane_id());
+        fa::dil_item(C.QKVD, C.OAB, bh >> 3, bh & 7, r, sidx, vl, lane_id());
     }
 }
 
@@ -729,13 +763,77 @@
 #ifndef F_ATTN
 #define F_ATTN 1
 #endif
+#ifndef F_PROBE
+#define F_PROBE 0
+#endif
 __device__ __forceinline__ void kr_rope(Ctx& C) {
-    for (long idx = C.gt; idx < (long)M * 16; idx += C.ngt) {
+    for (long idx = gt_id(); idx < (long)M * 16; idx += C.ngt) {
         const int m = (int)(idx >> 4), j = (int)(idx & 15), pos = m % SEQ;
         const float c = C.ROPET[2 * (pos * 16 + j)], s = C.ROPET[2 * (pos * 16 + j) + 1];
         const float t1 = bf2f(C.PS[(size_t)m * PSW + 640 + j]), t2 = bf2f(C.PS[(size_t)m * PSW + 656 + j]);
         C.KR[(size_t)m * 32 + j] = (bf16_t)f2bf(t1 * c - t2 * s); C.KR[(size_t)m * 32 + 16 + j] = (bf16_t)f2bf(t1 * s + t2 * c);
     }
+}
+
+#define XB_TMO      128
+#define XB_XCNT(j)  (256  + 64 * (j))
+#define XB_XSUB(j)  (1280 + 64 * (j))
+#define XB_XGEN(j)  (2304 + 64 * (j))
+#define XB_TOP      3328
+#define XB_TOPGEN   3392
+#define XCD_BAR_WORDS 3456
+#define XB_SPIN_CAP (1u << 22)
+__device__ __forceinline__ unsigned xb_ld(unsigned* p)              { return __hip_atomic_load(p, __ATOMIC_RELAXED, __HIP_MEMORY_SCOPE_AGENT); }
+__device__ __forceinline__ unsigned xb_add(unsigned* p, unsigned v) { return __hip_atomic_fetch_add(p, v, __ATOMIC_RELAXED, __HIP_MEMORY_SCOPE_AGENT); }
+__device__ __forceinline__ unsigned xb_xcc_id() { return (unsigned)__builtin_amdgcn_s_getreg((3 << 11) | 20) & 0xFu; }
+#define XB_SPIN(cond, bar) do { unsigned _sp = 0; while (cond) { __builtin_amdgcn_s_sleep(1); \
+    if ((++_sp & 255u) == 0u) { if (xb_ld(&(bar)[XB_TMO])) break; if (_sp > XB_SPIN_CAP) { atomicAdd(&(bar)[XB_TMO], 1u); break; } } } } while (0)
+struct XcdBarrier { unsigned* bar; unsigned x; volatile LAS unsigned* st; };
+__device__ __forceinline__ XcdBarrier xcd_barrier_post(unsigned* bar, volatile LAS unsigned* st) {
+    XcdBarrier b; b.bar = bar; b.x = xb_xcc_id(); b.st = st;
+    if (threadIdx.x == 0) (void)xb_add(&bar[XB_XCNT(b.x)], 1u);
+    return b;
+}
+__device__ __forceinline__ void xcd_barrier_complete(unsigned* bar, unsigned x, unsigned& nloc, unsigned& nx) {
+    const unsigned G = gridDim.x * gridDim.y * gridDim.z;
+    unsigned sum, cnt, mine, sp = 0u;
+    for (;;) {
+        sum = 0u; cnt = 0u; mine = 0u;
+#pragma unroll
+        for (unsigned j = 0; j < 16; ++j) { const unsigned c = xb_ld(&bar[XB_XCNT(j)]); sum += c; cnt += (c > 0u) ? 1u : 0u; mine = (j == x) ? c : mine; }
+        if (sum == G) break;
+        __builtin_amdgcn_s_sleep(1);
+        if ((++sp & 255u) == 0u) { if (xb_ld(&bar[XB_TMO])) break; if (sp > XB_SPIN_CAP) { atomicAdd(&bar[XB_TMO], 1u); break; } }
+    }
+    nloc = mine > 0u ? mine : 1u; nx = cnt > 0u ? cnt : 1u;
+}
+__device__ __forceinline__ void xcd_barrier(const XcdBarrier& b) {
+    asm volatile("s_waitcnt vmcnt(0)" ::: "memory");
+    __syncthreads();
+    if (threadIdx.x == 0) {
+        unsigned* bar = b.bar;
+        __builtin_amdgcn_s_waitcnt(0);
+        unsigned nloc = b.st[0], nx = b.st[1];
+        if (nloc == 0u) { xcd_barrier_complete(bar, b.x, nloc, nx); b.st[0] = nloc; b.st[1] = nx; }
+        const unsigned old = xb_add(&bar[XB_XSUB(b.x)], 1u);
+        const unsigned gen = old / nloc;
+        if (old + 1u == (gen + 1u) * nloc) {
+            __builtin_amdgcn_fence(__ATOMIC_RELEASE, "agent");
+            asm volatile("s_waitcnt vmcnt(0)" ::: "memory");
+            const unsigned og = xb_add(&bar[XB_TOP], 1u);
+            const unsigned tg = og / nx;
+            if (og + 1u == (tg + 1u) * nx) xb_add(&bar[XB_TOPGEN], 1u);
+            else XB_SPIN(xb_ld(&bar[XB_TOPGEN]) == tg, bar);
+            __builtin_amdgcn_fence(__ATOMIC_ACQUIRE, "agent");
+            xb_add(&bar[XB_XGEN(b.x)], 1u);
+            asm volatile("s_waitcnt vmcnt(0)" ::: "memory");
+        } else {
+            XB_SPIN(xb_ld(&bar[XB_XGEN(b.x)]) == gen, bar);
+            __builtin_amdgcn_fence(__ATOMIC_ACQUIRE, "agent");
+            asm volatile("s_waitcnt vmcnt(0)" ::: "memory");
+        }
+    }
+    __syncthreads();
 }
 
 constexpr int NTHREADS = 512;
@@ -747,9 +845,9 @@
     LAS unsigned char* lds = (LAS unsigned char*)lds_raw;
     cg::grid_group grid = cg::this_grid();
     Ctx C;
-    C.tid = threadIdx.x; C.lane = C.tid & 63; C.wave = __builtin_amdgcn_readfirstlane(C.tid >> 6);
+    C.wave = __builtin_amdgcn_readfirstlane((int)threadIdx.x >> 6);
     C.gw = blockIdx.x * (NTHREADS / 64) + C.wave; C.ngw = gridDim.x * (NTHREADS / 64);
-    C.gt = (long)blockIdx.x * NTHREADS + C.tid; C.ngt = (long)gridDim.x * NTHREADS;
+    C.ngt = (long)gridDim.x * NTHREADS;
     C.x = args.in[0]; C.w_in = args.in[1]; C.b_gate = args.in[2]; C.g_q_a = args.in[3]; C.w_uq = args.in[4]; C.g_kv_a = args.in[5]; C.w_ukv = args.in[6];
     C.w_o_mla = args.in[7]; C.w_o_dil = args.in[8]; C.w_out = args.in[9]; C.ln1_g = args.in[10]; C.ln1_b = args.in[11]; C.w_ff1 = args.in[12]; C.w_ff2 = args.in[13];
     C.ln2_g = args.in[14]; C.ln2_b = args.in[15]; C.out = args.out; C.ws = args.ws;
@@ -760,12 +858,29 @@
     C.KV = (bf16_t*)(ws + WS_KV); C.T = C.KV; C.HB = C.KV; C.OAB = (bf16_t*)(ws + WS_OAB); C.KR = (bf16_t*)(ws + WS_KR); C.HID = (bf16_t*)(ws + WS_HID);
 
     const int G = gridDim.x, cu = blockIdx.x;
-#define SYNC() grid.sync()
-    p0_prologue(C, lds); SYNC();
+    volatile LAS unsigned* misc = (volatile LAS unsigned*)(lds + 131072 + 320);
+    if (threadIdx.x < 16) misc[threadIdx.x] = 0u;
+    __syncthreads();
+    XcdBarrier xbar = xcd_barrier_post((unsigned*)(args.ws) + 1024, misc + 8);
+#if F_PROBE == 5
+#define SYNC() do { xcd_barrier(xbar); xcd_barrier(xbar); } while (0)
+#else
+#define SYNC() xcd_barrier(xbar)
+#endif
+    p0_prologue(C, lds);
+#if F_PROBE == 6
+    p0_prologue(C, lds);
+#endif
+    grid.sync();
 #if F_IN
     { pg8::Gemm g{C.XB, C.WIN, DM, DM, DM}; pg8::StaticOrder S; S.init(M, NIN, G, cu);
-      pg8::EpiIn E{C.PS, C.QKVD, C.GATES, C.b_gate, C.SUMSQ};
-      pg8::gemm_phase<pg8::EpiIn, pg8::StaticOrder, true>(lds, g, S, E); }
+      pg8::EpiIn E{C.PS, C.QKVD, C.GATES, C.b_gate, C.SUMSQ, true};
+      pg8::gemm_phase<pg8::EpiIn, pg8::StaticOrder, true>(lds, g, S, E);
+#if F_PROBE == 4
+      pg8::EpiIn E2{C.PS, C.QKVD, C.GATES, C.b_gate, C.SUMSQ, false};
+      pg8::gemm_phase<pg8::EpiIn, pg8::StaticOrder, true>(lds, g, S, E2);
+#endif
+    }
     SYNC();
 #else
     p1_naive(C); SYNC();
@@ -782,6 +897,15 @@
       pg8::gemm_phase<pg8::EpiKV, pg8::StaticOrder, true>(lds, g, S, E); }
 #endif
     kr_rope(C);
+#if F_PROBE == 7
+    { pg8::Gemm g{C.PS, C.WUQ, QLORA, PSW, QLORA}; pg8::StaticOrder S; S.init(M, 768, G, cu);
+      pg8::EpiQ E{C.Q, C.SUMSQ, C.ROPET};
+      pg8::gemm_phase<pg8::EpiQ, pg8::StaticOrder, true>(lds, g, S, E); }
+    { pg8::Gemm g{C.PS + QLORA, C.WUKV, KVLORA, PSW, KVLORA}; pg8::StaticOrder S; S.init(M, 1024, G, cu);
+      pg8::EpiKV E{C.KV, C.SUMSQ};
+      pg8::gemm_phase<pg8::EpiKV, pg8::StaticOrder, true>(lds, g, S, E); }
+    kr_rope(C);
+#endif
     SYNC();
 #else
     p2_naive(C); SYNC();
@@ -789,6 +913,11 @@
 #endif
 #if F_ATTN == 1
     p3_fast(C, lds);
+#if F_PROBE == 1
+    p3_fast_mla_only(C, lds);
+#elif F_PROBE == 2
+    p3_fast_dil_only(C, lds);
+#endif
 #elif F_ATTN == 2
     p3_naive_mla(C); p3_fast_dil_only(C, lds);
 #elif F_ATTN == 3
@@ -800,7 +929,11 @@
 #if F_MIX
     { pg8::Gemm g{C.OAB, C.WOAB, 512, 512, 512}; pg8::PairOrder S; S.init(M, 1024, G, cu);
       pg8::EpiMix E{C.GATES, C.T, C.MIXIN};
-      pg8::gemm_phase<pg8::EpiMix, pg8::PairOrder, true>(lds, g, S, E); }
+      pg8::gemm_phase<pg8::EpiMix, pg8::PairOrder, true>(lds, g, S, E);
+#if F_PROBE == 8
+      pg8::gemm_phase<pg8::EpiMix, pg8::PairOrder, true>(lds, g, S, E);
+#endif
+    }
     SYNC();
 #else
     p4_naive(C); SYNC();
@@ -809,16 +942,27 @@
 #if F_OUT
     { pg8::Gemm g{C.MIXIN, C.WOUT, DM, DM, DM}; pg8::StaticOrder S; S.init(M, DM, G, cu);
       pg8::EpiRes E{C.x, C.out};
-      pg8::gemm_phase<pg8::EpiRes, pg8::StaticOrder, true>(lds, g, S, E); }
+      pg8::gemm_phase<pg8::EpiRes, pg8::StaticOrder, true>(lds, g, S, E);
+#if F_PROBE == 9
+      pg8::gemm_phase<pg8::EpiRes, pg8::StaticOrder, true>(lds, g, S, E);
+#endif
+    }
     SYNC();
 #else
     p5_naive(C); SYNC();
+#endif
+#if F_PROBE == 10
+    ln_rows(C, C.ln1_g, C.ln1_b, C.PS, (float*)(C.ws + 100 * MiB));
 #endif
     ln_rows(C, C.ln1_g, C.ln1_b, C.HB); SYNC();
 #if F_FF1
     { pg8::Gemm g{C.HB, C.WFF1, DM, DM, DM}; pg8::StaticOrder S; S.init(M, DFF, G, cu);
       pg8::EpiSqRelu E{C.HID};
-      pg8::gemm_phase<pg8::EpiSqRelu, pg8::StaticOrder, true>(lds, g, S, E); }
+      pg8::gemm_phase<pg8::EpiSqRelu, pg8::StaticOrder, true>(lds, g, S, E);
+#if F_PROBE == 3
+      pg8::gemm_phase<pg8::EpiSqRelu, pg8::StaticOrder, true>(lds, g, S, E);
+#endif
+    }
     SYNC();
 #else
     p7_naive(C); SYNC();
@@ -830,6 +974,9 @@
     SYNC();
 #else
     p8_naive(C); SYNC();
+#endif
+#if F_PROBE == 10
+    ln_rows(C, C.ln2_g, C.ln2_b, nullptr, (float*)(C.ws + 300 * MiB));
 #endif
     ln_rows(C, C.ln2_g, C.ln2_b, nullptr);
 #undef SYNC
@@ -852,6 +999,7 @@
         grid = cus * per_cu;
     }
     if (grid < 0) return;
+    if (hipMemsetAsync(d_ws, 0, 65536, stream) != hipSuccess) { fprintf(stderr, "kernel_launch: memset of the barrier words failed\n"); return; }
     Args a{};
     for (int i = 0; i < 16; ++i) a.in[i] = (const float*)d_in[i];
     a.out = (float*)d_out; a.ws = (unsigned char*)d_ws; a.ph_lo = 0; a.ph_hi = NPHASES;
```
